# Kernel optimization log

Hardware: AMD Instinct MI355X
Metric: run time of the kernel (lower is better)

Reference implementation:

```python
"""Hybrid decoder trunk: DEPTH layers of parallel-branch token mixing plus a SwiGLU FFN.

Each layer computes:
  u   = RMSNorm(x)
  P   = u @ W_in                       single combined projection, columns split into
        [attn q|k|v, retention q|k|v|g, conv B|C|x, 3 branch gates]
  A   = sliding-window GQA (window 128, per-head sinks, partial rotary) -> 512 wide
  R   = multi-scale retention (chunkwise recurrent, per-head decay) -> 512 wide
  C   = short gated conv  B * conv3(C * x)                          -> 512 wide
  y_i = branch_i @ W_branch[i]  (each to D_MODEL)
  m   = sum_i sigmoid(gate_i) * y_i ; x = x + m @ W_out
  x   = x + SwiGLU(RMSNorm(x))
then a final RMSNorm.

Inputs: x (BATCH, SEQ, D_MODEL) float32 plus per-layer stacked weights.
Output: (BATCH, SEQ, D_MODEL).
"""
import jax, jax.numpy as jnp
from jax import lax
import numpy as np

D_MODEL = 1024
BATCH = 8
SEQ = 2048
DEPTH = 4

ATTN_Q_HEADS = 8
ATTN_KV_HEADS = 2
ATTN_HEAD_DIM = 64
ATTN_GROUP = ATTN_Q_HEADS // ATTN_KV_HEADS
WINDOW = 128
ATTN_BLOCK = 128
ROPE_THETA = 500000.0
ROPE_DIM = ATTN_HEAD_DIM // 4

RET_HEADS = 4
RET_QK_DIM = 64
RET_V_DIM = 128
RET_CHUNK = 128
RET_ROPE_THETA = 10000.0

CONV_CH = 512
CONV_WIDTH = 3

N_BRANCH = 3
BRANCH_W = 512

D_FF = ((8 * D_MODEL // 3 + 255) // 256) * 256

EPS = 1e-6

COL_SIZES = [
    ATTN_Q_HEADS * ATTN_HEAD_DIM,
    ATTN_KV_HEADS * ATTN_HEAD_DIM,
    ATTN_KV_HEADS * ATTN_HEAD_DIM,
    RET_HEADS * RET_QK_DIM,
    RET_HEADS * RET_QK_DIM,
    RET_HEADS * RET_V_DIM,
    RET_HEADS * RET_V_DIM,
    CONV_CH,
    CONV_CH,
    CONV_CH,
    N_BRANCH * D_MODEL,
]
D_IN = int(sum(COL_SIZES))
SPLIT_POINTS = [int(v) for v in np.cumsum(COL_SIZES)[:-1]]


def rms_norm(x, g):
    x32 = x.astype(jnp.float32)
    y = x32 * lax.rsqrt(jnp.mean(x32 * x32, axis=-1, keepdims=True) + EPS)
    return (y * g.astype(jnp.float32)).astype(x.dtype)


def rotary(x, rot_dim, theta):
    """Half-split rotary on the first rot_dim dims of x: (B, S, H, Dh)."""
    seq = x.shape[1]
    half = rot_dim // 2
    inv = theta ** (-jnp.arange(half, dtype=jnp.float32) / half)
    ang = jnp.arange(seq, dtype=jnp.float32)[:, None] * inv[None, :]
    cos = jnp.cos(ang)[None, :, None, :]
    sin = jnp.sin(ang)[None, :, None, :]
    xr = x[..., :rot_dim].astype(jnp.float32)
    x1, x2 = xr[..., :half], xr[..., half:]
    rot = jnp.concatenate([x1 * cos - x2 * sin, x2 * cos + x1 * sin], axis=-1)
    return jnp.concatenate([rot.astype(x.dtype), x[..., rot_dim:]], axis=-1)


def swa_attention(q, k, v, sinks):
    """Causal sliding-window GQA with per-head sink logits, banded 128-blocks.
    q: (B,S,Hq*Dh), k,v: (B,S,Hkv*Dh), sinks: (Hq,). Returns (B,S,Hq*Dh)."""
    b, s, _ = q.shape
    nb = s // ATTN_BLOCK
    dt = q.dtype
    q = rotary(q.reshape(b, s, ATTN_Q_HEADS, ATTN_HEAD_DIM), ROPE_DIM, ROPE_THETA)
    k = rotary(k.reshape(b, s, ATTN_KV_HEADS, ATTN_HEAD_DIM), ROPE_DIM, ROPE_THETA)
    v = v.reshape(b, s, ATTN_KV_HEADS, ATTN_HEAD_DIM)
    qb = (q.astype(jnp.float32) * ATTN_HEAD_DIM ** -0.5).reshape(
        b, nb, ATTN_BLOCK, ATTN_KV_HEADS, ATTN_GROUP, ATTN_HEAD_DIM)
    pad = ((0, 0), (ATTN_BLOCK, 0), (0, 0), (0, 0))
    kp = jnp.pad(k, pad).astype(jnp.float32).reshape(b, nb + 1, ATTN_BLOCK, ATTN_KV_HEADS, ATTN_HEAD_DIM)
    vp = jnp.pad(v, pad).astype(jnp.float32).reshape(b, nb + 1, ATTN_BLOCK, ATTN_KV_HEADS, ATTN_HEAD_DIM)
    kw = jnp.concatenate([kp[:, :-1], kp[:, 1:]], axis=2)
    vw = jnp.concatenate([vp[:, :-1], vp[:, 1:]], axis=2)
    qi = jnp.arange(ATTN_BLOCK)[:, None]
    kj = jnp.arange(2 * ATTN_BLOCK)[None, :]
    diff = ATTN_BLOCK + qi - kj
    n_idx = jnp.arange(nb)[:, None, None]
    kpos = (n_idx - 1) * ATTN_BLOCK + kj[None]
    mask = (diff[None] >= 0) & (diff[None] < WINDOW) & (kpos >= 0)
    scores = jnp.einsum('bnqhgd,bnkhd->bnhgqk', qb, kw)
    scores = jnp.where(mask[None, :, None, None], scores, -jnp.inf)
    sink = sinks.astype(jnp.float32).reshape(1, 1, ATTN_KV_HEADS, ATTN_GROUP, 1, 1)
    m = jnp.maximum(jnp.max(scores, axis=-1, keepdims=True), sink)
    p = jnp.exp(scores - m)
    denom = jnp.sum(p, axis=-1, keepdims=True) + jnp.exp(sink - m)
    p = p / denom
    out = jnp.einsum('bnhgqk,bnkhd->bnqhgd', p, vw)
    return out.reshape(b, s, ATTN_Q_HEADS * ATTN_HEAD_DIM).astype(dt)


def retention(q, k, v, g):
    """Multi-scale retention, chunkwise-recurrent form, followed by per-head
    RMS group norm and swish gate. q,k: (B,S,H*dk), v,g: (B,S,H*dv)."""
    b, s, _ = q.shape
    nc = s // RET_CHUNK
    dt = q.dtype
    q = rotary(q.reshape(b, s, RET_HEADS, RET_QK_DIM), RET_QK_DIM, RET_ROPE_THETA)
    k = rotary(k.reshape(b, s, RET_HEADS, RET_QK_DIM), RET_QK_DIM, RET_ROPE_THETA)
    qc = q.astype(jnp.float32).reshape(b, nc, RET_CHUNK, RET_HEADS, RET_QK_DIM)
    kc = (k.astype(jnp.float32) * RET_QK_DIM ** -0.5).reshape(b, nc, RET_CHUNK, RET_HEADS, RET_QK_DIM)
    vc = v.astype(jnp.float32).reshape(b, nc, RET_CHUNK, RET_HEADS, RET_V_DIM)
    log_gamma = jnp.log1p(-jnp.exp2(-(5.0 + jnp.arange(RET_HEADS, dtype=jnp.float32))))
    idx = jnp.arange(RET_CHUNK, dtype=jnp.float32)
    rel = idx[:, None] - idx[None, :]
    dmask = jnp.exp(jnp.where(rel[None] >= 0, log_gamma[:, None, None] * rel[None], -jnp.inf))
    att = jnp.einsum('bnqhd,bnkhd->bnhqk', qc, kc) * dmask[None, None]
    inner = jnp.einsum('bnhqk,bnkhe->bnqhe', att, vc)
    zeta = jnp.exp(log_gamma[:, None] * (RET_CHUNK - 1.0 - idx)[None])
    xi = jnp.exp(log_gamma[:, None] * (idx + 1.0)[None])
    chunk_decay = jnp.exp(log_gamma * RET_CHUNK)[None, :, None, None]
    kv = jnp.einsum('bnkhd,hk,bnkhe->nbhde', kc, zeta, vc)

    def step(state, kv_n):
        return chunk_decay * state + kv_n, state

    _, state_prev = lax.scan(step, jnp.zeros((b, RET_HEADS, RET_QK_DIM, RET_V_DIM), jnp.float32), kv)
    cross = jnp.einsum('bnqhd,hq,nbhde->bnqhe', qc, xi, state_prev)
    y = (inner + cross).reshape(b, s, RET_HEADS, RET_V_DIM)
    y = y * lax.rsqrt(jnp.mean(y * y, axis=-1, keepdims=True) + EPS)
    out = jax.nn.silu(g.reshape(b, s, RET_HEADS, RET_V_DIM).astype(jnp.float32)) * y
    return out.reshape(b, s, RET_HEADS * RET_V_DIM).astype(dt)


def short_conv(gate_b, gate_c, xv, w):
    """B * causal_depthwise_conv3(C * x). inputs (B,S,CONV_CH), w (3, CONV_CH)."""
    u = gate_c * xv
    y = lax.conv_general_dilated(
        u, w.astype(u.dtype)[:, None, :], window_strides=(1,),
        padding=[(CONV_WIDTH - 1, 0)], dimension_numbers=('NWC', 'WIO', 'NWC'),
        feature_group_count=CONV_CH)
    return gate_b * y


def token_mixer(u, w_in_l, sinks_l, conv_w_l, w_branch_l, b_gate_l, w_out_l):
    b, s, _ = u.shape
    proj = u @ w_in_l
    (aq, ak, av, rq, rk, rv, rg, cb, cc, cx, gates) = jnp.split(proj, SPLIT_POINTS, axis=-1)
    ya = swa_attention(aq, ak, av, sinks_l)
    yr = retention(rq, rk, rv, rg)
    yc = short_conv(cb, cc, cx, conv_w_l)
    branches = jnp.stack([ya, yr, yc], axis=-2)
    branch_out = jnp.einsum('bsnc,ncd->bsnd', branches, w_branch_l)
    g = jax.nn.sigmoid(gates.reshape(b, s, N_BRANCH, D_MODEL) + b_gate_l)
    merged = jnp.sum(g * branch_out, axis=-2)
    return merged @ w_out_l


def swiglu(u, wg, wu, wd):
    return (jax.nn.silu(u @ wg) * (u @ wu)) @ wd


def setup_inputs(seed: int = 0) -> dict:
    key = jax.random.key(seed)
    ks = jax.random.split(key, 14)
    f32 = jnp.float32
    nrm = lambda k, shp, sc: jax.random.normal(k, shp, f32) * sc
    return {
        "x": nrm(ks[0], (BATCH, SEQ, D_MODEL), 1.0),
        "norm_mix": 1.0 + nrm(ks[1], (DEPTH, D_MODEL), 0.02),
        "w_in": nrm(ks[2], (DEPTH, D_MODEL, D_IN), D_MODEL ** -0.5),
        "attn_sinks": nrm(ks[3], (DEPTH, ATTN_Q_HEADS), 0.5),
        "conv_w": nrm(ks[4], (DEPTH, CONV_WIDTH, CONV_CH), CONV_WIDTH ** -0.5),
        "w_branch": nrm(ks[5], (DEPTH, N_BRANCH, BRANCH_W, D_MODEL), BRANCH_W ** -0.5),
        "b_gate": nrm(ks[6], (DEPTH, N_BRANCH, D_MODEL), 0.1),
        "w_out": nrm(ks[7], (DEPTH, D_MODEL, D_MODEL), D_MODEL ** -0.5),
        "norm_ffn": 1.0 + nrm(ks[8], (DEPTH, D_MODEL), 0.02),
        "w_ffn_gate": nrm(ks[9], (DEPTH, D_MODEL, D_FF), D_MODEL ** -0.5),
        "w_ffn_up": nrm(ks[10], (DEPTH, D_MODEL, D_FF), D_MODEL ** -0.5),
        "w_ffn_down": nrm(ks[11], (DEPTH, D_FF, D_MODEL), D_FF ** -0.5),
        "norm_final": 1.0 + nrm(ks[12], (D_MODEL,), 0.02),
    }


def reference(x, norm_mix, w_in, attn_sinks, conv_w, w_branch, b_gate, w_out,
              norm_ffn, w_ffn_gate, w_ffn_up, w_ffn_down, norm_final):
    h = x
    for layer in range(DEPTH):
        u = rms_norm(h, norm_mix[layer])
        h = h + token_mixer(u, w_in[layer], attn_sinks[layer], conv_w[layer],
                            w_branch[layer], b_gate[layer], w_out[layer])
        u = rms_norm(h, norm_ffn[layer])
        h = h + swiglu(u, w_ffn_gate[layer], w_ffn_up[layer], w_ffn_down[layer])
    return rms_norm(h, norm_final)
```

## Files before the change

### kernel.hip

```cpp
#include <hip/hip_runtime.h>
#include <cstdio>
#include <cstdint>

#define LAS __attribute__((address_space(3)))
#define GAS __attribute__((address_space(1)))
typedef unsigned short bf16_t;
typedef short bf16x8 __attribute__((ext_vector_type(8)));
typedef float f32x4 __attribute__((ext_vector_type(4)));
typedef float f32x2 __attribute__((ext_vector_type(2)));
typedef unsigned u32x4 __attribute__((ext_vector_type(4)));
typedef unsigned u32x2 __attribute__((ext_vector_type(2)));
typedef __bf16 bf16x2_t __attribute__((ext_vector_type(2)));

constexpr int BATCH = 8, SEQ = 2048, DM = 1024, M = BATCH * SEQ, DEPTH = 4, DFF = 2816, DIN = 6912;
constexpr int PW = 3328;
constexpr int XW = 2560;
constexpr int NIN = 3840;
constexpr int NGU = 2 * DFF;
constexpr int KC = 1536;
constexpr float EPS = 1e-6f;
constexpr float LOG2E = 1.4426950408889634f;
constexpr float QSCALE = 0.18033688011112042f;

constexpr size_t MiB = 1u << 20;
constexpr size_t WS_CTL = 0, CTL_ZERO_BYTES = 65536;
constexpr size_t WS_SS = 376 * MiB;
constexpr size_t WS_TABA = 2 * MiB;
constexpr size_t WS_TABR = 2 * MiB + 131072;
constexpr size_t WS_W = 4 * MiB;
constexpr size_t WL_IN = 0, WL_C = 7864320, WL_OUT = 17301504, WL_GU = 19398656, WL_D = 30932992, WL_SIZE = 36700160;
constexpr size_t WS_X = 144 * MiB;
constexpr size_t WS_P = 224 * MiB;
constexpr size_t WS_MACC = WS_P, WS_MB = WS_P + 64 * MiB, WS_FF = WS_P;
constexpr size_t WS_GS = 328 * MiB;
constexpr size_t WS_KV = 360 * MiB;
constexpr size_t WS_END = 386 * MiB;
static_assert(WS_W + DEPTH * WL_SIZE <= WS_X, "weights");
static_assert((size_t)M * XW * 2 <= 80 * MiB && (size_t)M * PW * 2 <= 104 * MiB && (size_t)M * DFF * 2 <= 104 * MiB, "buffers");

constexpr int RING_BYTES = 131072, LDS_BYTES = 147456, MISC_OFF = RING_BYTES + 320;

__device__ __forceinline__ unsigned pk2(float lo, float hi) { f32x2 v = {lo, hi}; bf16x2_t b = __builtin_convertvector(v, bf16x2_t); return __builtin_bit_cast(unsigned, b); }
__device__ __forceinline__ float bflo(unsigned u) { return __uint_as_float(u << 16); }
__device__ __forceinline__ float bfhi(unsigned u) { return __uint_as_float(u & 0xffff0000u); }
__device__ __forceinline__ float bf2f(bf16_t b) { return __uint_as_float((unsigned)b << 16); }
__device__ __forceinline__ float fsilu(float x) { return x * __builtin_amdgcn_rcpf(1.f + __builtin_amdgcn_exp2f(-x * LOG2E)); }
__device__ __forceinline__ float fsigm(float x) { return __builtin_amdgcn_rcpf(1.f + __builtin_amdgcn_exp2f(-x * LOG2E)); }

struct Args {
    const float* x; const float* norm_mix; const float* w_in; const float* sinks; const float* conv_w; const float* w_branch; const float* b_gate; const float* w_out;
    const float* norm_ffn; const float* w_g; const float* w_u; const float* w_d; const float* norm_final;
    float* out; unsigned char* ws; int ph_lo, ph_hi;
};
#define MK_SINGLE 1
namespace pg8 {
constexpr int BM = 256, BK = 64, HALF = 128, HTB = HALF * BK * 2  , STAGE_BYTES = 8 * HTB, NXCD = 8, WGM = 8;

__host__ __device__ __forceinline__ int lds_byte(int r, int c) { const int st = (r >> 4) * 2 + (c >> 5), rr = r & 15, cc = c & 31, ob = rr * 64 + cc * 2; return st * 1024 + (ob ^ (((ob >> 9) & 1) << 5)); }
__host__ __device__ __forceinline__ void stage_rc(int b, int& R, int& C) { const int st = b / 1024, sb = b % 1024, swz = sb ^ (((sb >> 9) & 1) << 5); R = (st >> 1) * 16 + swz / 64; C = (st & 1) * 32 + (swz % 64) / 2; }
__host__ __device__ __forceinline__ int perm32(int rho) { const int n = rho >> 4, i = rho & 15; return 8 * (i >> 2) + 4 * n + (i & 3); }

struct Unit { const char* A; const char* B; int nt, pm, pn, kind, aux; };

__device__ __forceinline__ void tile_of(int L, int nM, int nN, int& pm, int& pn) {
    const int nwg = nM * nN; int wgid = L;
    { const int q = nwg / NXCD, r = nwg % NXCD, xcd = wgid % NXCD, off = wgid / NXCD; wgid = (xcd < r ? xcd * (q + 1) : r * (q + 1) + (xcd - r) * q) + off; }
    const int nig = WGM * nN, gid = wgid / nig, fm = gid * WGM, gsz = (nM - fm) < WGM ? (nM - fm) : WGM;
    pm = fm + ((wgid % nig) % gsz); pn = (wgid % nig) / gsz;
}

template <class Epi, class Sched>
__device__ __forceinline__ void gemm_phase(LAS unsigned char* lds, const int lda, const int ldb, const Sched& S, const Epi& E, const int tid) {
    const int wid = __builtin_amdgcn_readfirstlane(tid >> 6), lane = tid & 63, wr = wid >> 2, wc = wid & 3, fr = lane & 15, fq = lane >> 4;
    unsigned voffA[2], voffB[2];
#pragma unroll
    for (int i = 0; i < 2; ++i) { int R, C; stage_rc(tid * 16 + i * 8192, R, C); const int Rb = (R & ~31) + perm32(R & 31);
        voffA[i] = (unsigned)(R * lda + C) * 2u; voffB[i] = (unsigned)(Rb * ldb + C) * 2u; }
    const size_t kstep = (size_t)(BK * 2);
    const size_t hstepA = (size_t)HALF * lda * 2, hstepB = (size_t)HALF * ldb * 2;
    const unsigned ldsw = (unsigned)wid * 1024u;
    const int aoff = lds_byte(wr * 64 + fr, fq * 8), boff = lds_byte(wc * 32 + fr, fq * 8);
#define PG8_SA(b, h) (((b) * 2 + (h)) * HTB)
#define PG8_SB(b, h) ((4 + (b) * 2 + (h)) * HTB)
#define PG8_STAGE(bufoff, gbase, voff) do { _Pragma("unroll") for (int _i = 0; _i < 2; ++_i) \
        __builtin_amdgcn_global_load_lds((const unsigned*)((const char*)(gbase) + (voff)[_i]), (LAS unsigned*)(lds + (bufoff) + ldsw + _i * 8192), 16, 0, 0); } while (0)
#define PG8_LDA(dst, b, h) do { _Pragma("unroll") for (int m = 0; m < 4; ++m) _Pragma("unroll") for (int k = 0; k < 2; ++k) dst[m][k] = *(const LAS bf16x8*)(lds + PG8_SA(b, h) + aoff + m * 2048 + k * 1024); } while (0)
#define PG8_LDB(dst, b, h) do { _Pragma("unroll") for (int n = 0; n < 2; ++n) _Pragma("unroll") for (int k = 0; k < 2; ++k) dst[n][k] = *(const LAS bf16x8*)(lds + PG8_SB(b, h) + boff + n * 2048 + k * 1024); } while (0)
#define PG8_MMA(ai, bj, At, Bt) do { __builtin_amdgcn_s_setprio(1); _Pragma("unroll") for (int m = 0; m < 4; ++m) _Pragma("unroll") for (int n = 0; n < 2; ++n) _Pragma("unroll") for (int k = 0; k < 2; ++k) \
        acc[ai][bj][m][n] = __builtin_amdgcn_mfma_f32_16x16x32_bf16(Bt[n][k], At[m][k], acc[ai][bj][m][n], 0, 0, 0); __builtin_amdgcn_s_setprio(0); } while (0)
#define PG8_WAIT_V(n) asm volatile("s_waitcnt vmcnt(" #n ")" ::: "memory")
#define PG8_WAIT_L(n) asm volatile("s_waitcnt lgkmcnt(" #n ")" ::: "memory")
#define PG8_BAR __builtin_amdgcn_s_barrier()
#define PG8_SCHED __builtin_amdgcn_sched_barrier(0)
    Unit cur, nxt; int ui = 0;
    if (!S.next(0, cur)) return;
    f32x4 acc[2][2][4][2];
#pragma unroll
    for (int a = 0; a < 2; ++a)
#pragma unroll
        for (int b = 0; b < 2; ++b)
#pragma unroll
            for (int m = 0; m < 4; ++m)
#pragma unroll
                for (int n = 0; n < 2; ++n) acc[a][b][m][n] = (f32x4){0.f, 0.f, 0.f, 0.f};
    bf16x8 At[4][2], B0[2][2], B1[2][2];
    const char* cA = cur.A; const char* cB = cur.B;
    PG8_STAGE(PG8_SB(0, 0), cB, voffB); PG8_STAGE(PG8_SB(0, 1), cB + hstepB, voffB); PG8_STAGE(PG8_SA(0, 0), cA, voffA); PG8_STAGE(PG8_SA(0, 1), cA + hstepA, voffA);
    if (wr == 1) PG8_BAR;
    PG8_WAIT_V(2); PG8_BAR;
    PG8_STAGE(PG8_SB(1, 0), cB + kstep, voffB); PG8_STAGE(PG8_SA(1, 0), cA + kstep, voffA); PG8_STAGE(PG8_SB(1, 1), cB + hstepB + kstep, voffB);
    PG8_WAIT_V(6); PG8_BAR;
    for (;;) {
        const bool has_next = S.next(ui + 1, nxt);
        const char* nA = has_next ? nxt.A : cA; const char* nB = has_next ? nxt.B : cB;
        const int nt = cur.nt;
        for (int t = 0; t < nt; t += 2) {
            const bool last = (t == nt - 2);
            const char* a1 = cA + (size_t)(t + 1) * kstep;
            const char* a2 = last ? nA : cA + (size_t)(t + 2) * kstep; const char* b2 = last ? nB : cB + (size_t)(t + 2) * kstep;
            const char* a3 = a2 + kstep; const char* b3 = b2 + kstep;
            PG8_LDB(B0, 0, 0); PG8_LDB(B1, 0, 1); PG8_SCHED; PG8_LDA(At, 0, 0); PG8_STAGE(PG8_SA(1, 1), a1 + hstepA, voffA);
            PG8_WAIT_V(8); PG8_WAIT_L(0); PG8_BAR; PG8_MMA(0, 0, At, B0); PG8_MMA(0, 1, At, B1); PG8_BAR; PG8_SCHED;
            PG8_LDA(At, 0, 1); PG8_STAGE(PG8_SB(0, 0), b2, voffB); PG8_STAGE(PG8_SB(0, 1), b2 + hstepB, voffB); PG8_STAGE(PG8_SA(0, 0), a2, voffA);
            PG8_WAIT_V(8); PG8_WAIT_L(0); PG8_BAR; PG8_MMA(1, 0, At, B0); PG8_MMA(1, 1, At, B1); PG8_BAR; PG8_SCHED;
            PG8_LDB(B0, 1, 0); PG8_LDB(B1, 1, 1); PG8_SCHED; PG8_LDA(At, 1, 0); PG8_STAGE(PG8_SA(0, 1), a2 + hstepA, voffA);
            PG8_WAIT_V(8); PG8_WAIT_L(0); PG8_BAR; PG8_MMA(0, 0, At, B0); PG8_MMA(0, 1, At, B1); PG8_BAR; PG8_SCHED;
            PG8_LDA(At, 1, 1); PG8_STAGE(PG8_SB(1, 0), b3, voffB); PG8_STAGE(PG8_SB(1, 1), b3 + hstepB, voffB); PG8_STAGE(PG8_SA(1, 0), a3, voffA);
            PG8_WAIT_V(8); PG8_WAIT_L(0); PG8_BAR; PG8_MMA(1, 0, At, B0); PG8_MMA(1, 1, At, B1); PG8_BAR; PG8_SCHED;
        }
        if (wr == 0) PG8_BAR;
        E(acc, cur, wr, wc, fr, fq, tid);
        if (!has_next) break;
#pragma unroll
        for (int a = 0; a < 2; ++a)
#pragma unroll
            for (int b = 0; b < 2; ++b)
#pragma unroll
                for (int m = 0; m < 4; ++m)
#pragma unroll
                    for (int n = 0; n < 2; ++n) acc[a][b][m][n] = (f32x4){0.f, 0.f, 0.f, 0.f};
        cur = nxt; cA = nA; cB = nB; ++ui;
        if (wr == 1) PG8_BAR;
    }
    PG8_WAIT_V(0);
    PG8_BAR;
#undef PG8_SA
#undef PG8_SB
#undef PG8_STAGE
#undef PG8_LDA
#undef PG8_LDB
#undef PG8_MMA
#undef PG8_WAIT_V
#undef PG8_WAIT_L
#undef PG8_BAR
#undef PG8_SCHED
}
}
namespace pg8 {
#ifndef EPIC_TEST
#define EPIC_TEST(x) (x)
#endif
__device__ __forceinline__ float row_rstd(const float* ss, int row) {
    const f32x4* p = (const f32x4*)(ss + (size_t)row * 16); const f32x4 a = p[0], b = p[1], c = p[2], d = p[3];
    const float s = ((a[0] + a[1]) + (a[2] + a[3])) + ((b[0] + b[1]) + (b[2] + b[3])) + (((c[0] + c[1]) + (c[2] + c[3])) + ((d[0] + d[1]) + (d[2] + d[3])));
    return rsqrtf(s * (1.f / DM) + EPS);
}
enum { K_IN = 0, K_GATE = 1, K_BRANCH = 2, K_RES = 3, K_GU = 4 };

__device__ __forceinline__ f32x4 rot4(f32x4 v, f32x4 t) { return (f32x4){v[0] * t[0] - v[1] * t[1], v[1] * t[0] + v[0] * t[1], v[2] * t[2] - v[3] * t[3], v[3] * t[2] + v[2] * t[3]}; }

struct EpiIn {
    bf16_t* P; const float* ss; const f32x4* tabA; const f32x4* tabR;
    __device__ __forceinline__ void operator()(const f32x4 (&acc)[2][2][4][2], const Unit& u, int wr, int wc, int fr, int fq, int tid) const {
        asm volatile("" : "+v"(fr), "+v"(fq));
        const int pn = u.pn;
        const int cw = wc * 32 + 8 * fq;
        const int p0 = (wc & 1) * 32 + 8 * fq;
#pragma unroll
        for (int ai = 0; ai < 2; ++ai)
#pragma unroll
            for (int m = 0; m < 4; ++m) {
                const int row = u.pm * 256 + ai * 128 + wr * 64 + m * 16 + fr;
                const float rstd = row_rstd(ss, row);
                const int pos = row & (SEQ - 1);
#pragma unroll
                for (int bj = 0; bj < 2; ++bj) {
                    f32x4 v0 = acc[ai][bj][m][0] * rstd, v1 = acc[ai][bj][m][1] * rstd;
                    const int gc = pn * 256 + bj * 128 + cw;
                    if (pn >= 11) {
                        u32x2 w; w.x = pk2(v0[0] * v0[1], v0[2] * v0[3]); w.y = pk2(v1[0] * v1[1], v1[2] * v1[3]);
                        *(u32x2*)(P + (size_t)row * PW + 2816 + ((gc - 2816) >> 1)) = w;
                    } else {
                        if (pn < 2 || (pn == 2 && bj == 0)) {
                            if (p0 < 16) {
                                const f32x4 t0 = tabA[pos * 4 + (p0 >> 2)], t1 = tabA[pos * 4 + (p0 >> 2) + 1];
                                v0 = rot4(v0, t0); v1 = rot4(v1, t1);
                            }
                            if (pn < 2) { v0 = v0 * QSCALE; v1 = v1 * QSCALE; }
                        } else if (pn == 3 || pn == 4) {
                            const f32x4 t0 = tabR[pos * 16 + (p0 >> 2)], t1 = tabR[pos * 16 + (p0 >> 2) + 1];
                            v0 = rot4(v0, t0); v1 = rot4(v1, t1);
                            if (pn == 4) { v0 = v0 * 0.125f; v1 = v1 * 0.125f; }
                        } else if (pn == 7 || pn == 8) {
#pragma unroll
                            for (int j = 0; j < 4; ++j) { v0[j] = fsilu(v0[j]); v1[j] = fsilu(v1[j]); }
                        }
                        u32x4 w; w.x = pk2(v0[0], v0[1]); w.y = pk2(v0[2], v0[3]); w.z = pk2(v1[0], v1[1]); w.w = pk2(v1[2], v1[3]);
                        *(u32x4*)(P + (size_t)row * PW + gc) = w;
                    }
                }
            }
    }
};

struct EpiC {
    const float* ss; const float* bg; u32x4* Gs; f32x4* macc; bf16_t* mb;
    __device__ __forceinline__ void operator()(const f32x4 (&acc)[2][2][4][2], const Unit& u, int wr, int wc, int fr, int fq, int tid) const {
        asm volatile("" : "+v"(fr), "+v"(fq), "+v"(tid));
        const int cw = u.pn * 256 + wc * 32 + 8 * fq;
        if (EPIC_TEST(u.kind == K_GATE)) {
            const float* b = bg + u.aux * DM + cw;
#pragma unroll
            for (int ai = 0; ai < 2; ++ai)
#pragma unroll
                for (int m = 0; m < 4; ++m) {
                    const int row = u.pm * 256 + ai * 128 + wr * 64 + m * 16 + fr;
                    const float rstd = row_rstd(ss, row);
#pragma unroll
                    for (int bj = 0; bj < 2; ++bj) {
                        f32x4 v0 = acc[ai][bj][m][0] * rstd + *(const f32x4*)(b + bj * 128), v1 = acc[ai][bj][m][1] * rstd + *(const f32x4*)(b + bj * 128 + 4);
#pragma unroll
                        for (int j = 0; j < 4; ++j) { v0[j] = fsigm(v0[j]); v1[j] = fsigm(v1[j]); }
                        u32x4 w; w.x = pk2(v0[0], v0[1]); w.y = pk2(v0[2], v0[3]); w.z = pk2(v1[0], v1[1]); w.w = pk2(v1[2], v1[3]);
                        Gs[((ai * 4 + m) * 2 + bj) * 512 + tid] = w;
                    }
                    asm volatile("" ::: "memory");
                }
        } else {
            const int br = u.aux;
#pragma unroll
            for (int ai = 0; ai < 2; ++ai)
#pragma unroll
                for (int m = 0; m < 4; ++m) {
                    const int row = u.pm * 256 + ai * 128 + wr * 64 + m * 16 + fr;
#pragma unroll
                    for (int bj = 0; bj < 2; ++bj) {
                        const int idx = (ai * 4 + m) * 2 + bj;
                        const u32x4 g = Gs[idx * 512 + tid];
                        f32x4 v0 = acc[ai][bj][m][0] * (f32x4){bflo(g.x), bfhi(g.x), bflo(g.y), bfhi(g.y)};
                        f32x4 v1 = acc[ai][bj][m][1] * (f32x4){bflo(g.z), bfhi(g.z), bflo(g.w), bfhi(g.w)};
                        if (br > 0) { v0 = v0 + macc[(idx * 2) * 512 + tid]; v1 = v1 + macc[(idx * 2 + 1) * 512 + tid]; }
                        if (br < 2) { macc[(idx * 2) * 512 + tid] = v0; macc[(idx * 2 + 1) * 512 + tid] = v1; }
                        else { u32x4 w; w.x = pk2(v0[0], v0[1]); w.y = pk2(v0[2], v0[3]); w.z = pk2(v1[0], v1[1]); w.w = pk2(v1[2], v1[3]);
                               *(u32x4*)(mb + (size_t)row * DM + bj * 128 + cw) = w; }
                    }
                    asm volatile("" ::: "memory");
                }
        }
    }
};

struct EpiRes {
    const float* rin; float* H; bf16_t* hb; float* ssout;
    __device__ __forceinline__ void operator()(const f32x4 (&acc)[2][2][4][2], const Unit& u, int wr, int wc, int fr, int fq, int tid) const {
        asm volatile("" : "+v"(fr), "+v"(fq));
        const int cw = u.pn * 256 + wc * 32 + 8 * fq;
#pragma unroll
        for (int ai = 0; ai < 2; ++ai)
#pragma unroll
            for (int m = 0; m < 4; ++m) {
                const int row = u.pm * 256 + ai * 128 + wr * 64 + m * 16 + fr;
                float s = 0.f;
#pragma unroll
                for (int bj = 0; bj < 2; ++bj) {
                    const size_t o = (size_t)row * DM + bj * 128 + cw;
                    const f32x4 v0 = acc[ai][bj][m][0] + *(const f32x4*)(rin + o), v1 = acc[ai][bj][m][1] + *(const f32x4*)(rin + o + 4);
                    *(f32x4*)(H + o) = v0; *(f32x4*)(H + o + 4) = v1;
                    u32x4 w; w.x = pk2(v0[0], v0[1]); w.y = pk2(v0[2], v0[3]); w.z = pk2(v1[0], v1[1]); w.w = pk2(v1[2], v1[3]);
                    *(u32x4*)(hb + (size_t)row * XW + bj * 128 + cw) = w;
                    s += (v0[0] * v0[0] + v0[1] * v0[1]) + (v0[2] * v0[2] + v0[3] * v0[3]) + (v1[0] * v1[0] + v1[1] * v1[1]) + (v1[2] * v1[2] + v1[3] * v1[3]);
                }
                s += __shfl_xor(s, 16); s += __shfl_xor(s, 32);
                if (fq == 0) ssout[(size_t)row * 16 + u.pn * 4 + wc] = s;
            }
    }
};

struct EpiGU {
    const float* ss; bf16_t* ff;
    __device__ __forceinline__ void operator()(const f32x4 (&acc)[2][2][4][2], const Unit& u, int wr, int wc, int fr, int fq, int tid) const {
        asm volatile("" : "+v"(fr), "+v"(fq));
        const int cj = u.pn * 128 + wc * 16 + 4 * fq;
#pragma unroll
        for (int ai = 0; ai < 2; ++ai)
#pragma unroll
            for (int m = 0; m < 4; ++m) {
                const int row = u.pm * 256 + ai * 128 + wr * 64 + m * 16 + fr;
                const float rstd = row_rstd(ss, row);
#pragma unroll
                for (int bj = 0; bj < 2; ++bj) {
                    const f32x4 v0 = acc[ai][bj][m][0] * rstd, v1 = acc[ai][bj][m][1] * rstd;
                    u32x2 w; w.x = pk2(fsilu(v0[0]) * v0[1], fsilu(v0[2]) * v0[3]); w.y = pk2(fsilu(v1[0]) * v1[1], fsilu(v1[2]) * v1[3]);
                    *(u32x2*)(ff + (size_t)row * DFF + bj * 64 + cj) = w;
                }
            }
    }
};

struct SchedPlain {
    const char* A; const char* B; int lda, ldb, nt, nM, nN, G, c, kind;
    __device__ __forceinline__ bool next(int i, Unit& u) const {
        const int L = i * G + c; if (L >= nM * nN) return false;
        tile_of(L, nM, nN, u.pm, u.pn);
        u.A = A + (size_t)u.pm * 256 * lda * 2; u.B = B + (size_t)u.pn * 256 * ldb * 2; u.nt = nt; u.kind = kind; u.aux = 0; return true;
    }
};
struct SchedC {
    const char* X; const char* Wc; int G, c;
    __device__ __forceinline__ bool next(int i, Unit& u) const {
        const int j = i / 6, sub = i - 6 * j, L = j * G + c; if (L >= 64 * 4) return false;
        tile_of(L, 64, 4, u.pm, u.pn);
        const int br = sub >> 1; const bool gate = !(sub & 1);
        u.A = X + (size_t)u.pm * 256 * XW * 2 + (gate ? 0 : (1024 + 512 * br) * 2);
        u.B = Wc + (size_t)br * (1024 * KC * 2) + (size_t)u.pn * 256 * KC * 2 + (gate ? 0 : 1024 * 2);
        u.nt = gate ? 16 : 8; u.kind = gate ? K_GATE : K_BRANCH; u.aux = br; return true;
    }
};
}
__device__ const double INV_A[8] = {0.15915494309189535, 0.03086376340470123, 0.005985185712713705, 0.001160663641240061, 0.00022507907903927653, 4.364795279280289e-05, 8.464330808241401e-06, 1.6414262627950345e-06};
__device__ const double INV_R[32] = {0.15915494309189535, 0.11934937021124886, 0.08949940160889101, 0.06711508300522726, 0.050329212104487035, 0.03774158471741977, 0.0283021958306234, 0.02122365276477766,
    0.015915494309189534, 0.011934937021124886, 0.008949940160889102, 0.006711508300522725, 0.005032921210448704, 0.003774158471741977, 0.00283021958306234, 0.0021223652764777662,
    0.0015915494309189536, 0.0011934937021124885, 0.0008949940160889102, 0.0006711508300522726, 0.0005032921210448703, 0.00037741584717419774, 0.00028302195830623395, 0.0002122365276477766,
    0.00015915494309189535, 0.00011934937021124886, 8.949940160889102e-05, 6.711508300522725e-05, 5.0329212104487035e-05, 3.774158471741978e-05, 2.8302195830623396e-05, 2.122365276477766e-05};
__device__ __forceinline__ float lg_gamma(int h) { return h == 0 ? -0.04580368961312479f : h == 1 ? -0.02272007650008353f : h == 2 ? -0.011315313227834146f : -0.005646563141142062f; }
__device__ __forceinline__ float ex2(float x) { return __builtin_amdgcn_exp2f(x); }
__device__ __forceinline__ float wave_sum(float v) {
#pragma unroll
    for (int o = 1; o < 64; o <<= 1) v += __shfl_xor(v, o);
    return v;
}
#define LDS_WAIT() asm volatile("s_waitcnt lgkmcnt(0)" ::: "memory")

__device__ __forceinline__ int src_in(int n) {
    if (n < 640) { const int p = n & 63; return (p < 16) ? (n & ~63) + ((p & 1) ? 8 + (p >> 1) : (p >> 1)) : n; }
    if (n < 768) return n;
    if (n < 1280) { const int p = n & 63; return (n & ~63) + ((p & 1) ? 32 + (p >> 1) : (p >> 1)); }
    if (n < 2816) return n;
    const int j = (n - 2816) >> 1; return (n & 1) ? 3328 + j : 2816 + j;
}
__device__ __forceinline__ void cvt_item(const float* wcol, size_t ldw, const float* scale, bf16_t* dst, int ld, int k0, LAS float* scr, int lane) {
#pragma unroll 8
    for (int i = 0; i < 32; ++i) { const int kk = 2 * i + (lane >> 5); float v = wcol[(size_t)(k0 + kk) * ldw]; if (scale) v *= scale[k0 + kk]; scr[kk * 33 + (lane & 31)] = v; }
    LDS_WAIT(); asm volatile("" ::: "memory");
    const int c = lane & 7;
#pragma unroll
    for (int j = 0; j < 4; ++j) { const int n = (lane >> 3) + 8 * j; const LAS float* s = scr + (8 * c) * 33 + n;
        u32x4 o; o.x = pk2(s[0 * 33], s[1 * 33]); o.y = pk2(s[2 * 33], s[3 * 33]); o.z = pk2(s[4 * 33], s[5 * 33]); o.w = pk2(s[6 * 33], s[7 * 33]);
        *(u32x4*)(dst + (size_t)n * ld + k0 + 8 * c) = o; }
    LDS_WAIT(); asm volatile("" ::: "memory");
}
constexpr int CV_J0 = 1920, CV_J1 = 1536, CV_J2 = 768, CV_J3 = 512, CV_J4 = 2816, CV_J5 = 1408, CV_PER_LAYER = CV_J0 + CV_J1 + CV_J2 + CV_J3 + CV_J4 + CV_J5;
__device__ __forceinline__ void phase_prologue(const Args& a, LAS unsigned char* lds, int G, const int tid) {
    const int lane = tid & 63, wave = tid >> 6;
    const int gw = blockIdx.x * 8 + wave, NGW = G * 8;
    LAS float* scr = (LAS float*)(lds + wave * 16384);
    const int ln = lane & 31;
    for (int it = gw; it < DEPTH * CV_PER_LAYER; it += NGW) {
        const int l = it / CV_PER_LAYER; int r = it - l * CV_PER_LAYER;
        bf16_t* Wl = (bf16_t*)(a.ws + WS_W + (size_t)l * WL_SIZE);
        if (r < CV_J0) { const int kb = r / 120, nb = r % 120, n = nb * 32 + ln;
            cvt_item(a.w_in + (size_t)l * DM * DIN + src_in(n), DIN, a.norm_mix + l * DM, Wl + WL_IN / 2 + (size_t)nb * 32 * DM, DM, kb * 64, scr, lane); continue; } r -= CV_J0;
        if (r < CV_J1) { const int kb = r / 96, nb = r % 96, n = nb * 32 + ln;
            cvt_item(a.w_in + (size_t)l * DM * DIN + 3840 + n, DIN, a.norm_mix + l * DM, Wl + WL_C / 2 + (size_t)nb * 32 * KC, KC, kb * 64, scr, lane); continue; } r -= CV_J1;
        if (r < CV_J2) { const int kb = r / 96, nb = r % 96, n = nb * 32 + ln, i = n >> 10;
            cvt_item(a.w_branch + ((size_t)(l * 3 + i) * 512) * DM + (n & 1023), DM, nullptr, Wl + WL_C / 2 + (size_t)nb * 32 * KC + 1024, KC, kb * 64, scr, lane); continue; } r -= CV_J2;
        if (r < CV_J3) { const int kb = r / 32, nb = r % 32, n = nb * 32 + ln;
            cvt_item(a.w_out + (size_t)l * DM * DM + n, DM, nullptr, Wl + WL_OUT / 2 + (size_t)nb * 32 * DM, DM, kb * 64, scr, lane); continue; } r -= CV_J3;
        if (r < CV_J4) { const int kb = r / 176, nb = r % 176, n = nb * 32 + ln;
            cvt_item(((n & 1) ? a.w_u : a.w_g) + (size_t)l * DM * DFF + (n >> 1), DFF, a.norm_ffn + l * DM, Wl + WL_GU / 2 + (size_t)nb * 32 * DM, DM, kb * 64, scr, lane); continue; } r -= CV_J4;
        { const int kb = r / 32, nb = r % 32, n = nb * 32 + ln;
            cvt_item(a.w_d + (size_t)l * DFF * DM + n, DM, nullptr, Wl + WL_D / 2 + (size_t)nb * 32 * DFF, DFF, kb * 64, scr, lane); }
    }
    bf16_t* X = (bf16_t*)(a.ws + WS_X); float* ss = (float*)(a.ws + WS_SS);
    for (int row = gw; row < M; row += NGW) {
        const f32x4* xr = (const f32x4*)(a.x + (size_t)row * DM) + lane; float s = 0.f;
#pragma unroll
        for (int j = 0; j < 4; ++j) { const f32x4 v = xr[64 * j]; s += (v[0] * v[0] + v[1] * v[1]) + (v[2] * v[2] + v[3] * v[3]);
            u32x2 w; w.x = pk2(v[0], v[1]); w.y = pk2(v[2], v[3]); *(u32x2*)(X + (size_t)row * XW + (64 * j + lane) * 4) = w; }
        s = wave_sum(s); if (lane < 16) ss[(size_t)row * 16 + lane] = (lane == 0) ? s : 0.f;
    }
    const int gt = blockIdx.x * 512 + tid, NT = G * 512;
    f32x2* tabA = (f32x2*)(a.ws + WS_TABA); f32x2* tabR = (f32x2*)(a.ws + WS_TABR);
    for (int i = gt; i < SEQ * 8; i += NT) { double rev = (double)(i >> 3) * INV_A[i & 7]; rev -= __builtin_floor(rev); const float r = (float)rev; tabA[i] = (f32x2){__builtin_amdgcn_cosf(r), __builtin_amdgcn_sinf(r)}; }
    for (int i = gt; i < SEQ * 32; i += NT) { double rev = (double)(i >> 5) * INV_R[i & 31]; rev -= __builtin_floor(rev); const float r = (float)rev; tabR[i] = (f32x2){__builtin_amdgcn_cosf(r), __builtin_amdgcn_sinf(r)}; }
}

__device__ __forceinline__ void attn_naive(LAS unsigned char* lds, const bf16_t* P, bf16_t* X, const float* sinks, int unit, const int tid) {
    const int b = unit >> 5, n = (unit >> 1) & 15, g = unit & 1;
    LAS bf16_t* Ks = (LAS bf16_t*)lds; LAS bf16_t* Vs = Ks + 256 * 72;
    const long row0 = (long)b * SEQ + n * 128 - 128;
    for (int c = tid; c < 2048; c += 512) {
        const int key = c >> 3, ch = c & 7; u32x4 kv = {0u, 0u, 0u, 0u}, vv = {0u, 0u, 0u, 0u};
        if (n > 0 || key >= 128) { const bf16_t* src = P + (size_t)(row0 + key) * PW + g * 64 + ch * 8; kv = *(const u32x4*)(src + 512); vv = *(const u32x4*)(src + 640); }
        *(LAS u32x4*)(Ks + key * 72 + ch * 8) = kv; *(LAS u32x4*)(Vs + key * 72 + ch * 8) = vv;
    }
    __syncthreads();
    const int r = tid & 127, hq = g * 4 + (tid >> 7);
    const size_t qrow = (size_t)b * SEQ + n * 128 + r;
    float q[64], o[64];
    { const u32x4* qp = (const u32x4*)(P + qrow * PW + hq * 64);
#pragma unroll
      for (int c = 0; c < 8; ++c) { const u32x4 w = qp[c]; q[8 * c] = bflo(w.x); q[8 * c + 1] = bfhi(w.x); q[8 * c + 2] = bflo(w.y); q[8 * c + 3] = bfhi(w.y); q[8 * c + 4] = bflo(w.z); q[8 * c + 5] = bfhi(w.z); q[8 * c + 6] = bflo(w.w); q[8 * c + 7] = bfhi(w.w); } }
#pragma unroll
    for (int d = 0; d < 64; ++d) o[d] = 0.f;
    float mx = sinks[hq] * LOG2E, l = 1.f;
    for (int j = 0; j < 128; ++j) {
        const int kt = r + 1 + j; const bool valid = (n > 0) || (kt >= 128);
        const LAS u32x4* kp = (const LAS u32x4*)(Ks + kt * 72);
        float s = 0.f;
#pragma unroll
        for (int c = 0; c < 8; ++c) { const u32x4 w = kp[c];
            s += q[8 * c] * bflo(w.x) + q[8 * c + 1] * bfhi(w.x) + q[8 * c + 2] * bflo(w.y) + q[8 * c + 3] * bfhi(w.y) + q[8 * c + 4] * bflo(w.z) + q[8 * c + 5] * bfhi(w.z) + q[8 * c + 6] * bflo(w.w) + q[8 * c + 7] * bfhi(w.w); }
        s = valid ? s : -INFINITY;
        const float mn = fmaxf(mx, s), sc = ex2(mx - mn), p = ex2(s - mn);
        l = l * sc + p; mx = mn;
        const LAS u32x4* vp = (const LAS u32x4*)(Vs + kt * 72);
#pragma unroll
        for (int c = 0; c < 8; ++c) { const u32x4 w = vp[c];
            o[8 * c] = o[8 * c] * sc + p * bflo(w.x); o[8 * c + 1] = o[8 * c + 1] * sc + p * bfhi(w.x); o[8 * c + 2] = o[8 * c + 2] * sc + p * bflo(w.y); o[8 * c + 3] = o[8 * c + 3] * sc + p * bfhi(w.y);
            o[8 * c + 4] = o[8 * c + 4] * sc + p * bflo(w.z); o[8 * c + 5] = o[8 * c + 5] * sc + p * bfhi(w.z); o[8 * c + 6] = o[8 * c + 6] * sc + p * bflo(w.w); o[8 * c + 7] = o[8 * c + 7] * sc + p * bfhi(w.w); }
    }
    const float il = 1.f / l;
    u32x4* op = (u32x4*)(X + qrow * XW + 1024 + hq * 64);
#pragma unroll
    for (int c = 0; c < 8; ++c) { u32x4 w; w.x = pk2(o[8 * c] * il, o[8 * c + 1] * il); w.y = pk2(o[8 * c + 2] * il, o[8 * c + 3] * il); w.z = pk2(o[8 * c + 4] * il, o[8 * c + 5] * il); w.w = pk2(o[8 * c + 6] * il, o[8 * c + 7] * il); op[c] = w; }
    __syncthreads();
}

__device__ __forceinline__ void kv_naive(LAS unsigned char* lds, const bf16_t* P, float* kv, int unit, const int tid) {
    const int b = unit >> 6, h = (unit >> 4) & 3, n = unit & 15;
    LAS float* kz = (LAS float*)lds; LAS float* vs = kz + 128 * 64;
    const size_t rowc = (size_t)b * SEQ + n * 128; const float lg = lg_gamma(h);
    for (int i = tid; i < 128 * 8; i += 512) { const int tok = i >> 3, ch = i & 7; const u32x4 w = *(const u32x4*)(P + (rowc + tok) * PW + 1024 + h * 64 + ch * 8); const float z = ex2((float)(127 - tok) * lg);
        LAS float* d = kz + tok * 64 + ch * 8; d[0] = bflo(w.x) * z; d[1] = bfhi(w.x) * z; d[2] = bflo(w.y) * z; d[3] = bfhi(w.y) * z; d[4] = bflo(w.z) * z; d[5] = bfhi(w.z) * z; d[6] = bflo(w.w) * z; d[7] = bfhi(w.w) * z; }
    for (int i = tid; i < 128 * 16; i += 512) { const int tok = i >> 4, ch = i & 15; const u32x4 w = *(const u32x4*)(P + (rowc + tok) * PW + 1280 + h * 128 + ch * 8);
        LAS float* d = vs + tok * 128 + ch * 8; d[0] = bflo(w.x); d[1] = bfhi(w.x); d[2] = bflo(w.y); d[3] = bfhi(w.y); d[4] = bflo(w.z); d[5] = bfhi(w.z); d[6] = bflo(w.w); d[7] = bfhi(w.w); }
    __syncthreads();
    const int e = tid & 127, d0 = (tid >> 7) * 16;
    float acc[16];
#pragma unroll
    for (int dd = 0; dd < 16; ++dd) acc[dd] = 0.f;
    for (int tok = 0; tok < 128; ++tok) { const float vv = vs[tok * 128 + e];
#pragma unroll
        for (int dd = 0; dd < 16; ++dd) acc[dd] += kz[tok * 64 + d0 + dd] * vv; }
#pragma unroll
    for (int dd = 0; dd < 16; ++dd) kv[((size_t)unit * 64 + d0 + dd) * 128 + e] = acc[dd];
    __syncthreads();
}

__device__ __forceinline__ void ret_naive(LAS unsigned char* lds, const bf16_t* P, const float* kv, bf16_t* X, int unit, const int tid) {
    const int b = unit >> 6, h = (unit >> 4) & 3, n = unit & 15;
    LAS float* St = (LAS float*)lds;
    LAS bf16_t* qs = (LAS bf16_t*)(lds + 32768);
    LAS bf16_t* ks = (LAS bf16_t*)(lds + 49152);
    LAS bf16_t* vs = (LAS bf16_t*)(lds + 65536);
    const size_t rowc = (size_t)b * SEQ + n * 128; const float lg = lg_gamma(h);
    { const int e = tid & 127, d0 = (tid >> 7) * 16; float s[16];
#pragma unroll
      for (int dd = 0; dd < 16; ++dd) s[dd] = 0.f;
      for (int j = 0; j < n; ++j) { const float w = ex2((float)((n - 1 - j) * 128) * lg); const float* kj = kv + ((size_t)(unit - n + j) * 64 + d0) * 128 + e;
#pragma unroll
          for (int dd = 0; dd < 16; ++dd) s[dd] += w * kj[dd * 128]; }
#pragma unroll
      for (int dd = 0; dd < 16; ++dd) St[(d0 + dd) * 128 + e] = s[dd]; }
    for (int i = tid; i < 128 * 8; i += 512) { const int tok = i >> 3, ch = i & 7; const bf16_t* src = P + (rowc + tok) * PW + h * 64 + ch * 8;
        *(LAS u32x4*)(qs + tok * 64 + ch * 8) = *(const u32x4*)(src + 768); *(LAS u32x4*)(ks + tok * 64 + ch * 8) = *(const u32x4*)(src + 1024); }
    for (int i = tid; i < 128 * 16; i += 512) { const int tok = i >> 4, ch = i & 15; *(LAS u32x4*)(vs + tok * 128 + ch * 8) = *(const u32x4*)(P + (rowc + tok) * PW + 1280 + h * 128 + ch * 8); }
    __syncthreads();
    const int r = tid >> 2, e0 = (tid & 3) * 32;
    float q[64], y[32];
    { const LAS u32x4* qp = (const LAS u32x4*)(qs + r * 64);
#pragma unroll
      for (int c = 0; c < 8; ++c) { const u32x4 w = qp[c]; q[8 * c] = bflo(w.x); q[8 * c + 1] = bfhi(w.x); q[8 * c + 2] = bflo(w.y); q[8 * c + 3] = bfhi(w.y); q[8 * c + 4] = bflo(w.z); q[8 * c + 5] = bfhi(w.z); q[8 * c + 6] = bflo(w.w); q[8 * c + 7] = bfhi(w.w); } }
#pragma unroll
    for (int ee = 0; ee < 32; ++ee) y[ee] = 0.f;
#pragma unroll 2
    for (int d = 0; d < 64; ++d) { const float qd = bf2f(qs[r * 64 + d]); const LAS f32x4* sp = (const LAS f32x4*)(St + d * 128 + e0);
#pragma unroll
        for (int c = 0; c < 8; ++c) { const f32x4 sv = sp[c]; y[4 * c] += qd * sv[0]; y[4 * c + 1] += qd * sv[1]; y[4 * c + 2] += qd * sv[2]; y[4 * c + 3] += qd * sv[3]; } }
    { const float xi = ex2((float)(r + 1) * lg);
#pragma unroll
      for (int ee = 0; ee < 32; ++ee) y[ee] *= xi; }
    const int rmax = (tid | 63) >> 2;
    for (int kk = 0; kk <= rmax; ++kk) {
        const LAS u32x4* kp = (const LAS u32x4*)(ks + kk * 64);
        float s = 0.f;
#pragma unroll
        for (int c = 0; c < 8; ++c) { const u32x4 w = kp[c];
            s += q[8 * c] * bflo(w.x) + q[8 * c + 1] * bfhi(w.x) + q[8 * c + 2] * bflo(w.y) + q[8 * c + 3] * bfhi(w.y) + q[8 * c + 4] * bflo(w.z) + q[8 * c + 5] * bfhi(w.z) + q[8 * c + 6] * bflo(w.w) + q[8 * c + 7] * bfhi(w.w); }
        const float aw = (kk <= r) ? s * ex2((float)(r - kk) * lg) : 0.f;
        const LAS u32x4* vp = (const LAS u32x4*)(vs + kk * 128 + e0);
#pragma unroll
        for (int c = 0; c < 4; ++c) { const u32x4 w = vp[c];
            y[8 * c] += aw * bflo(w.x); y[8 * c + 1] += aw * bfhi(w.x); y[8 * c + 2] += aw * bflo(w.y); y[8 * c + 3] += aw * bfhi(w.y); y[8 * c + 4] += aw * bflo(w.z); y[8 * c + 5] += aw * bfhi(w.z); y[8 * c + 6] += aw * bflo(w.w); y[8 * c + 7] += aw * bfhi(w.w); }
    }
    float sq = 0.f;
#pragma unroll
    for (int ee = 0; ee < 32; ++ee) sq += y[ee] * y[ee];
    sq += __shfl_xor(sq, 1); sq += __shfl_xor(sq, 2);
    const float rs = rsqrtf(sq * (1.f / 128.f) + EPS);
    const u32x4* gp = (const u32x4*)(P + (rowc + r) * PW + 1792 + h * 128 + e0);
    u32x4* op = (u32x4*)(X + (rowc + r) * XW + 1536 + h * 128 + e0);
#pragma unroll
    for (int c = 0; c < 4; ++c) { const u32x4 gw = gp[c]; u32x4 w;
        w.x = pk2(y[8 * c] * rs * bflo(gw.x), y[8 * c + 1] * rs * bfhi(gw.x)); w.y = pk2(y[8 * c + 2] * rs * bflo(gw.y), y[8 * c + 3] * rs * bfhi(gw.y));
        w.z = pk2(y[8 * c + 4] * rs * bflo(gw.z), y[8 * c + 5] * rs * bfhi(gw.z)); w.w = pk2(y[8 * c + 6] * rs * bflo(gw.w), y[8 * c + 7] * rs * bfhi(gw.w)); op[c] = w; }
    __syncthreads();
}

__device__ __forceinline__ void conv_all(const bf16_t* P, const float* cw, bf16_t* X, int G, const int tid) {
    const int gt = blockIdx.x * 512 + tid, NT = G * 512;
    for (int i = gt; i < M * 64; i += NT) {
        const int row = i >> 6, ch = i & 63, t = row & (SEQ - 1);
        const bf16_t* p = P + (size_t)row * PW + ch * 8;
        const u32x4 cb = *(const u32x4*)(p + 2304), u0 = *(const u32x4*)(p + 2816);
        u32x4 u1 = {0u, 0u, 0u, 0u}, u2 = {0u, 0u, 0u, 0u};
        if (t >= 1) u1 = *(const u32x4*)(p + 2816 - PW);
        if (t >= 2) u2 = *(const u32x4*)(p + 2816 - 2 * PW);
        const f32x4 w0a = *(const f32x4*)(cw + ch * 8), w0b = *(const f32x4*)(cw + ch * 8 + 4), w1a = *(const f32x4*)(cw + 512 + ch * 8), w1b = *(const f32x4*)(cw + 512 + ch * 8 + 4),
                    w2a = *(const f32x4*)(cw + 1024 + ch * 8), w2b = *(const f32x4*)(cw + 1024 + ch * 8 + 4);
        u32x4 o;
        o.x = pk2(bflo(cb.x) * (w0a[0] * bflo(u2.x) + w1a[0] * bflo(u1.x) + w2a[0] * bflo(u0.x)), bfhi(cb.x) * (w0a[1] * bfhi(u2.x) + w1a[1] * bfhi(u1.x) + w2a[1] * bfhi(u0.x)));
        o.y = pk2(bflo(cb.y) * (w0a[2] * bflo(u2.y) + w1a[2] * bflo(u1.y) + w2a[2] * bflo(u0.y)), bfhi(cb.y) * (w0a[3] * bfhi(u2.y) + w1a[3] * bfhi(u1.y) + w2a[3] * bfhi(u0.y)));
        o.z = pk2(bflo(cb.z) * (w0b[0] * bflo(u2.z) + w1b[0] * bflo(u1.z) + w2b[0] * bflo(u0.z)), bfhi(cb.z) * (w0b[1] * bfhi(u2.z) + w1b[1] * bfhi(u1.z) + w2b[1] * bfhi(u0.z)));
        o.w = pk2(bflo(cb.w) * (w0b[2] * bflo(u2.w) + w1b[2] * bflo(u1.w) + w2b[2] * bflo(u0.w)), bfhi(cb.w) * (w0b[3] * bfhi(u2.w) + w1b[3] * bfhi(u1.w) + w2b[3] * bfhi(u0.w)));
        *(u32x4*)(X + (size_t)row * XW + 2048 + ch * 8) = o;
    }
}

__device__ __forceinline__ void final_norm(float* H, const float* ss, const float* g, int G, const int tid) {
    const int lane = tid & 63, gw = blockIdx.x * 8 + (tid >> 6), NGW = G * 8;
    for (int row = gw; row < M; row += NGW) {
        const float rstd = pg8::row_rstd(ss, row);
        f32x4* hr = (f32x4*)(H + (size_t)row * DM) + lane; const f32x4* gr = (const f32x4*)g + lane;
#pragma unroll
        for (int j = 0; j < 4; ++j) hr[64 * j] = hr[64 * j] * rstd * gr[64 * j];
    }
}
typedef float f32x16 __attribute__((ext_vector_type(16)));
#define MFMA32(a, b, c) __builtin_amdgcn_mfma_f32_32x32x16_bf16((a), (b), (c), 0, 0, 0)
__device__ __forceinline__ int crow(int i, int hh) { return (i & 3) + 8 * (i >> 2) + 4 * hh; }
__device__ __forceinline__ bf16x8 pack8(const f32x16& v, int s) {
    u32x4 t; t.x = pk2(v[8 * s], v[8 * s + 1]); t.y = pk2(v[8 * s + 2], v[8 * s + 3]); t.z = pk2(v[8 * s + 4], v[8 * s + 5]); t.w = pk2(v[8 * s + 6], v[8 * s + 7]);
    return __builtin_bit_cast(bf16x8, t);
}
__device__ __forceinline__ bf16x8 join8(u32x2 a, u32x2 b) { u32x4 t = {a.x, a.y, b.x, b.y}; return __builtin_bit_cast(bf16x8, t); }
__device__ __forceinline__ void tr_store8(LAS unsigned* T32, int pitch32, int c0, int p, u32x4 w0, u32x4 w1) {
    LAS unsigned* t = T32 + c0 * pitch32 + p;
    t[0 * pitch32] = (w0.x & 0xffffu) | (w1.x << 16); t[1 * pitch32] = (w0.x >> 16) | (w1.x & 0xffff0000u);
    t[2 * pitch32] = (w0.y & 0xffffu) | (w1.y << 16); t[3 * pitch32] = (w0.y >> 16) | (w1.y & 0xffff0000u);
    t[4 * pitch32] = (w0.z & 0xffffu) | (w1.z << 16); t[5 * pitch32] = (w0.z >> 16) | (w1.z & 0xffff0000u);
    t[6 * pitch32] = (w0.w & 0xffffu) | (w1.w << 16); t[7 * pitch32] = (w0.w >> 16) | (w1.w & 0xffff0000u);
}

__device__ __forceinline__ void attn_mfma(LAS unsigned char* lds, const bf16_t* P, bf16_t* X, const float* sinks, int unit, const int tid) {
    const int lane = tid & 63, wid = __builtin_amdgcn_readfirstlane(tid >> 6), r32 = lane & 31, hh = lane >> 5;
    const int b = unit >> 5, n = (unit >> 1) & 15, g = unit & 1;
    LAS bf16_t* Ks = (LAS bf16_t*)lds;
    LAS bf16_t* Vt = Ks + 256 * 72;
    const long row0 = (long)b * SEQ + n * 128 - 128;
    for (int c = tid; c < 2048; c += 512) {
        const int key = c >> 3, ch = c & 7; u32x4 kv = {0u, 0u, 0u, 0u};
        if (n > 0 || key >= 128) kv = *(const u32x4*)(P + (size_t)(row0 + key) * PW + 512 + g * 64 + ch * 8);
        *(LAS u32x4*)(Ks + key * 72 + ch * 8) = kv;
    }
    for (int it = tid; it < 1024; it += 512) {
        const int kp = it & 127, ch = it >> 7; u32x4 w0 = {0u, 0u, 0u, 0u}, w1 = {0u, 0u, 0u, 0u};
        if (n > 0 || kp >= 64) { const bf16_t* src = P + (size_t)(row0 + 2 * kp) * PW + 640 + g * 64 + ch * 8; w0 = *(const u32x4*)src; w1 = *(const u32x4*)(src + PW); }
        tr_store8((LAS unsigned*)Vt, 130, ch * 8, kp, w0, w1);
    }
    __syncthreads();
    const int hq = g * 4 + (wid >> 1);
    const float sink2 = sinks[hq] * LOG2E;
    for (int pass = 0; pass < 2; ++pass) {
        const int r0 = (wid & 1) * 64 + pass * 32;
        const size_t qrow = (size_t)b * SEQ + n * 128 + r0 + r32;
        bf16x8 qf[4];
        { const bf16_t* qp = P + qrow * PW + hq * 64 + 8 * hh;
#pragma unroll
          for (int s = 0; s < 4; ++s) qf[s] = *(const bf16x8*)(qp + 16 * s); }
        f32x16 S[5];
#pragma unroll
        for (int j = 0; j < 5; ++j) {
#pragma unroll
            for (int i = 0; i < 16; ++i) S[j][i] = 0.f;
            const LAS bf16_t* kp = Ks + (r0 + 32 * j + r32) * 72 + 8 * hh;
#pragma unroll
            for (int s = 0; s < 4; ++s) S[j] = MFMA32(*(const LAS bf16x8*)(kp + 16 * s), qf[s], S[j]);
        }
#pragma unroll
        for (int i = 0; i < 16; ++i) { const int c = crow(i, hh); if (c <= r32) S[0][i] = -INFINITY; if (c > r32) S[4][i] = -INFINITY; }
        if (n == 0) {
#pragma unroll
            for (int j = 0; j < 4; ++j) if (r0 + 32 * j < 128) {
#pragma unroll
                for (int i = 0; i < 16; ++i) S[j][i] = -INFINITY; }
        }
        float mx = sink2;
#pragma unroll
        for (int j = 0; j < 5; ++j)
#pragma unroll
            for (int i = 0; i < 16; ++i) mx = fmaxf(mx, S[j][i]);
        mx = fmaxf(mx, __shfl_xor(mx, 32));
        float l = 0.f;
#pragma unroll
        for (int j = 0; j < 5; ++j)
#pragma unroll
            for (int i = 0; i < 16; ++i) { const float p = ex2(S[j][i] - mx); S[j][i] = p; l += p; }
        l += __shfl_xor(l, 32);
        l += ex2(sink2 - mx);
        f32x16 o[2];
#pragma unroll
        for (int i = 0; i < 16; ++i) { o[0][i] = 0.f; o[1][i] = 0.f; }
#pragma unroll
        for (int j = 0; j < 5; ++j)
#pragma unroll
            for (int s = 0; s < 2; ++s) {
                const bf16x8 pf = pack8(S[j], s);
#pragma unroll
                for (int dt = 0; dt < 2; ++dt) {
                    const LAS bf16_t* vp = Vt + (32 * dt + r32) * 260 + r0 + 32 * j + 16 * s + 4 * hh;
                    o[dt] = MFMA32(join8(*(const LAS u32x2*)vp, *(const LAS u32x2*)(vp + 8)), pf, o[dt]);
                }
            }
        const float il = 1.f / l;
        bf16_t* op = X + qrow * XW + 1024 + hq * 64 + 4 * hh;
#pragma unroll
        for (int dt = 0; dt < 2; ++dt)
#pragma unroll
            for (int g4 = 0; g4 < 4; ++g4) { u32x2 w; w.x = pk2(o[dt][4 * g4] * il, o[dt][4 * g4 + 1] * il); w.y = pk2(o[dt][4 * g4 + 2] * il, o[dt][4 * g4 + 3] * il);
                *(u32x2*)(op + 32 * dt + 8 * g4) = w; }
    }
    __syncthreads();
}

__device__ __forceinline__ void kv_mfma(LAS unsigned char* lds, const bf16_t* P, float* kvT, int unit, const int tid) {
    const int lane = tid & 63, wid = __builtin_amdgcn_readfirstlane(tid >> 6), r32 = lane & 31, hh = lane >> 5;
    const int b = unit >> 6, h = (unit >> 4) & 3, n = unit & 15;
    LAS bf16_t* Kt = (LAS bf16_t*)lds;
    LAS bf16_t* Vt = Kt + 64 * 136;
    const size_t rowc = (size_t)b * SEQ + n * 128; const float lg = lg_gamma(h);
    { const int tp = tid & 63, ch = tid >> 6;
      const bf16_t* src = P + (rowc + 2 * tp) * PW + 1024 + h * 64 + ch * 8; const u32x4 w0 = *(const u32x4*)src, w1 = *(const u32x4*)(src + PW);
      const float z0 = ex2((float)(127 - 2 * tp) * lg), z1 = ex2((float)(126 - 2 * tp) * lg);
      LAS unsigned* t = (LAS unsigned*)Kt + (ch * 8) * 68 + tp;
      t[0 * 68] = pk2(bflo(w0.x) * z0, bflo(w1.x) * z1); t[1 * 68] = pk2(bfhi(w0.x) * z0, bfhi(w1.x) * z1); t[2 * 68] = pk2(bflo(w0.y) * z0, bflo(w1.y) * z1); t[3 * 68] = pk2(bfhi(w0.y) * z0, bfhi(w1.y) * z1);
      t[4 * 68] = pk2(bflo(w0.z) * z0, bflo(w1.z) * z1); t[5 * 68] = pk2(bfhi(w0.z) * z0, bfhi(w1.z) * z1); t[6 * 68] = pk2(bflo(w0.w) * z0, bflo(w1.w) * z1); t[7 * 68] = pk2(bfhi(w0.w) * z0, bfhi(w1.w) * z1); }
    for (int it = tid; it < 1024; it += 512) {
        const int tp = it & 63, ch = it >> 6; const bf16_t* src = P + (rowc + 2 * tp) * PW + 1280 + h * 128 + ch * 8;
        tr_store8((LAS unsigned*)Vt, 68, ch * 8, tp, *(const u32x4*)src, *(const u32x4*)(src + PW));
    }
    __syncthreads();
    const int et = wid >> 1, dt = wid & 1;
    f32x16 acc;
#pragma unroll
    for (int i = 0; i < 16; ++i) acc[i] = 0.f;
    const LAS bf16_t* ap = Vt + (32 * et + r32) * 136 + 8 * hh; const LAS bf16_t* bp = Kt + (32 * dt + r32) * 136 + 8 * hh;
#pragma unroll
    for (int s = 0; s < 8; ++s) acc = MFMA32(*(const LAS bf16x8*)(ap + 16 * s), *(const LAS bf16x8*)(bp + 16 * s), acc);
    float* o = kvT + ((size_t)unit * 128 + 32 * et) * 64 + 32 * dt + r32;
#pragma unroll
    for (int i = 0; i < 16; ++i) o[crow(i, hh) * 64] = acc[i];
    __syncthreads();
}

__device__ __forceinline__ void ret_mfma(LAS unsigned char* lds, const bf16_t* P, const float* kvT, bf16_t* X, int unit, const int tid) {
    const int lane = tid & 63, wid = __builtin_amdgcn_readfirstlane(tid >> 6), r32 = lane & 31, hh = lane >> 5;
    const int b = unit >> 6, h = (unit >> 4) & 3, n = unit & 15;
    LAS bf16_t* St = (LAS bf16_t*)lds;
    LAS bf16_t* Ks = St + 128 * 72;
    LAS bf16_t* Vt = Ks + 128 * 72;
    LAS float* ssq = (LAS float*)(Vt + 128 * 136);
    const size_t rowc = (size_t)b * SEQ + n * 128; const float lg = lg_gamma(h);
    { const int e = tid >> 2, d0 = (tid & 3) * 16; f32x4 s[4];
#pragma unroll
      for (int k = 0; k < 4; ++k) s[k] = (f32x4){0.f, 0.f, 0.f, 0.f};
      for (int j = 0; j < n; ++j) { const float w = ex2((float)((n - 1 - j) * 128) * lg); const f32x4* kj = (const f32x4*)(kvT + ((size_t)(unit - n + j) * 128 + e) * 64 + d0);
#pragma unroll
          for (int k = 0; k < 4; ++k) s[k] = s[k] + kj[k] * w; }
      u32x4 w0, w1; w0.x = pk2(s[0][0], s[0][1]); w0.y = pk2(s[0][2], s[0][3]); w0.z = pk2(s[1][0], s[1][1]); w0.w = pk2(s[1][2], s[1][3]);
      w1.x = pk2(s[2][0], s[2][1]); w1.y = pk2(s[2][2], s[2][3]); w1.z = pk2(s[3][0], s[3][1]); w1.w = pk2(s[3][2], s[3][3]);
      *(LAS u32x4*)(St + e * 72 + d0) = w0; *(LAS u32x4*)(St + e * 72 + d0 + 8) = w1; }
    for (int c = tid; c < 1024; c += 512) { const int key = c >> 3, ch = c & 7; *(LAS u32x4*)(Ks + key * 72 + ch * 8) = *(const u32x4*)(P + (rowc + key) * PW + 1024 + h * 64 + ch * 8); }
    for (int it = tid; it < 1024; it += 512) {
        const int tp = it & 63, ch = it >> 6; const bf16_t* src = P + (rowc + 2 * tp) * PW + 1280 + h * 128 + ch * 8;
        tr_store8((LAS unsigned*)Vt, 68, ch * 8, tp, *(const u32x4*)src, *(const u32x4*)(src + PW));
    }
    __syncthreads();
    const int rb = wid >> 1, eh = wid & 1;
    const size_t qrow = rowc + 32 * rb + r32;
    bf16x8 qf[4];
    { const bf16_t* qp = P + qrow * PW + 768 + h * 64 + 8 * hh;
#pragma unroll
      for (int s = 0; s < 4; ++s) qf[s] = *(const bf16x8*)(qp + 16 * s); }
    f32x16 o[2];
#pragma unroll
    for (int i = 0; i < 16; ++i) { o[0][i] = 0.f; o[1][i] = 0.f; }
#pragma unroll
    for (int et = 0; et < 2; ++et) { const LAS bf16_t* sp = St + (64 * eh + 32 * et + r32) * 72 + 8 * hh;
#pragma unroll
        for (int s = 0; s < 4; ++s) o[et] = MFMA32(*(const LAS bf16x8*)(sp + 16 * s), qf[s], o[et]); }
    { const float xi = ex2((float)(32 * rb + r32 + 1) * lg);
#pragma unroll
      for (int i = 0; i < 16; ++i) { o[0][i] *= xi; o[1][i] *= xi; } }
    for (int kt = 0; kt <= rb; ++kt) {
        f32x16 S;
#pragma unroll
        for (int i = 0; i < 16; ++i) S[i] = 0.f;
        const LAS bf16_t* kp = Ks + (32 * kt + r32) * 72 + 8 * hh;
#pragma unroll
        for (int s = 0; s < 4; ++s) S = MFMA32(*(const LAS bf16x8*)(kp + 16 * s), qf[s], S);
#pragma unroll
        for (int i = 0; i < 16; ++i) { const int diff = 32 * (rb - kt) + r32 - crow(i, hh); S[i] = diff >= 0 ? S[i] * ex2((float)diff * lg) : 0.f; }
#pragma unroll
        for (int s = 0; s < 2; ++s) {
            const bf16x8 pf = pack8(S, s);
#pragma unroll
            for (int et = 0; et < 2; ++et) {
                const LAS bf16_t* vp = Vt + (64 * eh + 32 * et + r32) * 136 + 32 * kt + 16 * s + 4 * hh;
                o[et] = MFMA32(join8(*(const LAS u32x2*)vp, *(const LAS u32x2*)(vp + 8)), pf, o[et]);
            }
        }
    }
    float sq = 0.f;
#pragma unroll
    for (int i = 0; i < 16; ++i) sq += o[0][i] * o[0][i] + o[1][i] * o[1][i];
    sq += __shfl_xor(sq, 32);
    if (hh == 0) ssq[eh * 128 + 32 * rb + r32] = sq;
    __syncthreads();
    const float rs = rsqrtf((ssq[32 * rb + r32] + ssq[128 + 32 * rb + r32]) * (1.f / 128.f) + EPS);
    const bf16_t* gp = P + qrow * PW + 1792 + h * 128 + 64 * eh + 4 * hh;
    bf16_t* op = X + qrow * XW + 1536 + h * 128 + 64 * eh + 4 * hh;
#pragma unroll
    for (int et = 0; et < 2; ++et)
#pragma unroll
        for (int g4 = 0; g4 < 4; ++g4) { const u32x2 gw = *(const u32x2*)(gp + 32 * et + 8 * g4); u32x2 w;
            w.x = pk2(o[et][4 * g4] * rs * bflo(gw.x), o[et][4 * g4 + 1] * rs * bfhi(gw.x)); w.y = pk2(o[et][4 * g4 + 2] * rs * bflo(gw.y), o[et][4 * g4 + 3] * rs * bfhi(gw.y));
            *(u32x2*)(op + 32 * et + 8 * g4) = w; }
    __syncthreads();
}
#define XB_TMO      128
#define XB_XCNT(j)  (256  + 64 * (j))
#define XB_XSUB(j)  (1280 + 64 * (j))
#define XB_XGEN(j)  (2304 + 64 * (j))
#define XB_TOP      3328
#define XB_TOPGEN   3392
#define XCD_BAR_WORDS 3456
#define XB_SPIN_CAP (1u << 18)
__device__ __forceinline__ unsigned xb_ld(unsigned* p)              { return __hip_atomic_load(p, __ATOMIC_RELAXED, __HIP_MEMORY_SCOPE_AGENT); }
__device__ __forceinline__ unsigned xb_add(unsigned* p, unsigned v) { return __hip_atomic_fetch_add(p, v, __ATOMIC_RELAXED, __HIP_MEMORY_SCOPE_AGENT); }
__device__ __forceinline__ unsigned xb_xcc_id() { return (unsigned)__builtin_amdgcn_s_getreg((3 << 11) | 20) & 0xFu; }
#define XB_SPIN(cond, bar) do { unsigned _sp = 0; while (cond) { __builtin_amdgcn_s_sleep(1); \
    if ((++_sp & 255u) == 0u) { if (xb_ld(&(bar)[XB_TMO])) break; if (_sp > XB_SPIN_CAP) { atomicAdd(&(bar)[XB_TMO], 1u); break; } } } } while (0)
struct XcdBarrier { unsigned* bar; unsigned x; volatile LAS unsigned* st; };
__device__ __forceinline__ XcdBarrier xcd_barrier_post(unsigned* bar, volatile LAS unsigned* st) {
    XcdBarrier b; b.bar = bar; b.x = xb_xcc_id(); b.st = st;
    if (threadIdx.x == 0) (void)xb_add(&bar[XB_XCNT(b.x)], 1u);
    return b;
}
__device__ __forceinline__ void xcd_barrier_complete(unsigned* bar, unsigned x, unsigned& nloc, unsigned& nx) {
    const unsigned G = gridDim.x * gridDim.y * gridDim.z;
    unsigned sum, cnt, mine, sp = 0u;
    for (;;) {
        sum = 0u; cnt = 0u; mine = 0u;
#pragma unroll
        for (unsigned j = 0; j < 16; ++j) { const unsigned c = xb_ld(&bar[XB_XCNT(j)]); sum += c; cnt += (c > 0u) ? 1u : 0u; mine = (j == x) ? c : mine; }
        if (sum == G) break;
        __builtin_amdgcn_s_sleep(1);
        if ((++sp & 255u) == 0u) { if (xb_ld(&bar[XB_TMO])) break; if (sp > XB_SPIN_CAP) { atomicAdd(&bar[XB_TMO], 1u); break; } }
    }
    nloc = mine > 0u ? mine : 1u; nx = cnt > 0u ? cnt : 1u;
}
__device__ __forceinline__ void xcd_barrier(const XcdBarrier& b) {
    asm volatile("s_waitcnt vmcnt(0)" ::: "memory");
    __syncthreads();
    if (threadIdx.x == 0) {
        unsigned* bar = b.bar;
        __builtin_amdgcn_s_waitcnt(0);
        unsigned nloc = b.st[0], nx = b.st[1];
        if (nloc == 0u) { xcd_barrier_complete(bar, b.x, nloc, nx); b.st[0] = nloc; b.st[1] = nx; }
        const unsigned old = xb_add(&bar[XB_XSUB(b.x)], 1u);
        const unsigned gen = old / nloc;
        if (old + 1u == (gen + 1u) * nloc) {
            __builtin_amdgcn_fence(__ATOMIC_RELEASE, "agent");
            asm volatile("s_waitcnt vmcnt(0)" ::: "memory");
            const unsigned og = xb_add(&bar[XB_TOP], 1u);
            const unsigned tg = og / nx;
            if (og + 1u == (tg + 1u) * nx) xb_add(&bar[XB_TOPGEN], 1u);
            else XB_SPIN(xb_ld(&bar[XB_TOPGEN]) == tg, bar);
            __builtin_amdgcn_fence(__ATOMIC_ACQUIRE, "agent");
            xb_add(&bar[XB_XGEN(b.x)], 1u);
            asm volatile("s_waitcnt vmcnt(0)" ::: "memory");
        } else {
            XB_SPIN(xb_ld(&bar[XB_XGEN(b.x)]) == gen, bar);
            __builtin_amdgcn_fence(__ATOMIC_ACQUIRE, "agent");
            asm volatile("s_waitcnt vmcnt(0)" ::: "memory");
        }
    }
    __syncthreads();
}

constexpr int NPH = 30;
#ifndef PHM
#define PHM 0x1ff
#endif
#ifndef MIX_NAIVE
#define MIX_NAIVE 0
#endif
#ifndef DBLM
#define DBLM 0
#endif
__global__ void __launch_bounds__(512, 2) mk_fwd(Args a) {
    extern __shared__ __attribute__((aligned(16))) unsigned char lds_raw[];
    LAS unsigned char* lds = (LAS unsigned char*)lds_raw;
    const int G = gridDim.x, c = blockIdx.x;
    volatile LAS unsigned* MISC = (volatile LAS unsigned*)(lds + MISC_OFF);
    if (threadIdx.x < 32) MISC[threadIdx.x] = 0u;
    __syncthreads();
    unsigned* ctl = (unsigned*)(a.ws + WS_CTL);
    XcdBarrier bar; bar.bar = ctl + 4096; bar.x = 0; bar.st = nullptr;
    const bool multi = (a.ph_hi - a.ph_lo) > 1;
    if (multi) bar = xcd_barrier_post(ctl + 4096, MISC + 8);

    bf16_t* X = (bf16_t*)(a.ws + WS_X); bf16_t* P = (bf16_t*)(a.ws + WS_P); float* ss = (float*)(a.ws + WS_SS);
    float* kvb = (float*)(a.ws + WS_KV);
    for (int ph = a.ph_lo; ph < a.ph_hi; ++ph) {
        const int kind_ = (ph == 0) ? 0 : (ph == NPH - 1) ? 1 : 2 + (ph - 1) % 7;
        for (int rep_ = 0; rep_ < (((DBLM >> kind_) & 1) ? 2 : 1); ++rep_) {
        if (rep_) __syncthreads();
        int tid = threadIdx.x; asm volatile("" : "+v"(tid));
        if (ph == 0) { if (PHM & 1) phase_prologue(a, lds, G, tid); }
        else if (ph == NPH - 1) { if (PHM & 2) final_norm(a.out, ss + (size_t)8 * M * 16, a.norm_final, G, tid); }
        else {
            const int l = (ph - 1) / 7, sub = (ph - 1) % 7;
            const char* Wl = (const char*)(a.ws + WS_W + (size_t)l * WL_SIZE);
            if (sub == 0 && (PHM & 4)) {
                pg8::SchedPlain S{(const char*)X, Wl + WL_IN, XW, DM, DM / 64, M / 256, NIN / 256, G, c, pg8::K_IN};
                pg8::EpiIn E{P, ss + (size_t)(2 * l) * M * 16, (const f32x4*)(a.ws + WS_TABA), (const f32x4*)(a.ws + WS_TABR)};
                pg8::gemm_phase(lds, XW, DM, S, E, tid);
            } else if (sub == 1 && (PHM & 8)) {
#if MIX_NAIVE & 1
                for (int u = c; u < 256; u += G) attn_naive(lds, P, X, a.sinks + l * 8, u, tid);
#else
                for (int u = c; u < 256; u += G) attn_mfma(lds, P, X, a.sinks + l * 8, u, tid);
#endif
#if MIX_NAIVE & 2
                for (int u = c; u < 512; u += G) kv_naive(lds, P, kvb, u, tid);
#else
                for (int u = c; u < 512; u += G) kv_mfma(lds, P, kvb, u, tid);
#endif
                conv_all(P, a.conv_w + l * 3 * 512, X, G, tid);
            } else if (sub == 2 && (PHM & 16)) {
#if MIX_NAIVE & 2
                for (int u = c; u < 512; u += G) ret_naive(lds, P, kvb, X, u, tid);
#else
                for (int u = c; u < 512; u += G) ret_mfma(lds, P, kvb, X, u, tid);
#endif
            } else if (sub == 3 && (PHM & 32)) {
                pg8::SchedC S{(const char*)X, Wl + WL_C, G, c};
                pg8::EpiC E{ss + (size_t)(2 * l) * M * 16, a.b_gate + l * 3 * DM, (u32x4*)(a.ws + WS_GS) + (size_t)c * 8192, (f32x4*)(a.ws + WS_MACC) + (size_t)c * 16384, (bf16_t*)(a.ws + WS_MB)};
                pg8::gemm_phase(lds, XW, KC, S, E, tid);
            } else if (sub == 4 && (PHM & 64)) {
                pg8::SchedPlain S{(const char*)(a.ws + WS_MB), Wl + WL_OUT, DM, DM, DM / 64, M / 256, DM / 256, G, c, pg8::K_RES};
                pg8::EpiRes E{l == 0 ? a.x : a.out, a.out, X, ss + (size_t)(2 * l + 1) * M * 16};
                pg8::gemm_phase(lds, DM, DM, S, E, tid);
            } else if (sub == 5 && (PHM & 128)) {
                pg8::SchedPlain S{(const char*)X, Wl + WL_GU, XW, DM, DM / 64, M / 256, NGU / 256, G, c, pg8::K_GU};
                pg8::EpiGU E{ss + (size_t)(2 * l + 1) * M * 16, (bf16_t*)(a.ws + WS_FF)};
                pg8::gemm_phase(lds, XW, DM, S, E, tid);
            } else if (sub == 6 && (PHM & 256)) {
                pg8::SchedPlain S{(const char*)(a.ws + WS_FF), Wl + WL_D, DFF, DFF, DFF / 64, M / 256, DM / 256, G, c, pg8::K_RES};
                pg8::EpiRes E{a.out, a.out, X, ss + (size_t)(2 * l + 2) * M * 16};
                pg8::gemm_phase(lds, DFF, DFF, S, E, tid);
            }
        }
        }
        if (ph + 1 < a.ph_hi) xcd_barrier(bar);
    }
}

#ifndef MK_SINGLE
#define MK_SINGLE 0
#endif
extern "C" void kernel_launch(void* const* d_in, const int* in_sizes, int n_in, void* d_out, int out_size, void* d_ws, size_t ws_size, hipStream_t stream) {
    static int grid = 0;
    if (grid == 0) {
        if (n_in != 13 || out_size != M * DM || ws_size < WS_END) { fprintf(stderr, "kernel_launch: unexpected shapes (n_in %d, out %d, ws %zu)\n", n_in, out_size, ws_size); grid = -1; return; }
        int dev = 0, cus = 0, per_cu = 0;
        if (hipGetDevice(&dev) != hipSuccess || hipDeviceGetAttribute(&cus, hipDeviceAttributeMultiprocessorCount, dev) != hipSuccess) { grid = -1; return; }
        if (hipFuncSetAttribute((const void*)mk_fwd, hipFuncAttributeMaxDynamicSharedMemorySize, LDS_BYTES) != hipSuccess) { fprintf(stderr, "kernel_launch: hipFuncSetAttribute failed\n"); grid = -1; return; }
        if (hipOccupancyMaxActiveBlocksPerMultiprocessor(&per_cu, (const void*)mk_fwd, 512, LDS_BYTES) != hipSuccess || per_cu < 1) { fprintf(stderr, "kernel_launch: occupancy query says %d\n", per_cu); per_cu = 1; }
        (void)hipGetLastError();
        grid = cus;
        if (grid > 256) grid = 256;
    }
    if (grid < 0) return;
    (void)hipMemsetAsync((char*)d_ws + WS_CTL, 0, CTL_ZERO_BYTES, stream);
    Args a{};
    a.x = (const float*)d_in[0]; a.norm_mix = (const float*)d_in[1]; a.w_in = (const float*)d_in[2]; a.sinks = (const float*)d_in[3]; a.conv_w = (const float*)d_in[4];
    a.w_branch = (const float*)d_in[5]; a.b_gate = (const float*)d_in[6]; a.w_out = (const float*)d_in[7]; a.norm_ffn = (const float*)d_in[8];
    a.w_g = (const float*)d_in[9]; a.w_u = (const float*)d_in[10]; a.w_d = (const float*)d_in[11]; a.norm_final = (const float*)d_in[12];
    a.out = (float*)d_out; a.ws = (unsigned char*)d_ws;
#if MK_SINGLE
    a.ph_lo = 0; a.ph_hi = NPH;
    hipLaunchKernelGGL(mk_fwd, dim3(grid), dim3(512), LDS_BYTES, stream, a);
#else
    for (int ph = 0; ph < NPH; ++ph) { a.ph_lo = ph; a.ph_hi = ph + 1; hipLaunchKernelGGL(mk_fwd, dim3(grid), dim3(512), LDS_BYTES, stream, a); }
#endif
}
```

Measured before the change: 3.440 ms.

## Fuse branch GEMMs into one K-concatenated pass and keep residual in bf16

The three branch projections are merged into a single K=1536 GEMM against pre-scaled stacked branch weights. A mid-loop hook rescales the accumulator by gate ratios at each branch boundary, which removes the fp32 macc round-trips. The residual stream is carried in the bf16 X buffer instead of fp32 out between layers, and weight conversion is vectorised. Accumulator zeroing moves into the epilogues, retention and attention loads are hoisted or batched, and retention units are reordered. Keeping the residual in bf16 and dividing by gates loses precision, and the gate division can blow up when a gate is near zero.

```diff
diff --git a/kernel.hip b/kernel.hip
--- a/kernel.hip
+++ b/kernel.hip
@@ -24,17 +24,17 @@
 
 constexpr size_t MiB = 1u << 20;
 constexpr size_t WS_CTL = 0, CTL_ZERO_BYTES = 65536;
-constexpr size_t WS_SS = 376 * MiB;
+constexpr size_t WS_SS = 388 * MiB;
 constexpr size_t WS_TABA = 2 * MiB;
 constexpr size_t WS_TABR = 2 * MiB + 131072;
 constexpr size_t WS_W = 4 * MiB;
-constexpr size_t WL_IN = 0, WL_C = 7864320, WL_OUT = 17301504, WL_GU = 19398656, WL_D = 30932992, WL_SIZE = 36700160;
-constexpr size_t WS_X = 144 * MiB;
-constexpr size_t WS_P = 224 * MiB;
+constexpr size_t WL_IN = 0, WL_C = 7864320, WL_B = 17301504, WL_OUT = 20447232, WL_GU = 22544384, WL_D = 34078720, WL_SIZE = 39845888;
+constexpr size_t WS_X = 156 * MiB;
+constexpr size_t WS_P = 236 * MiB;
 constexpr size_t WS_MACC = WS_P, WS_MB = WS_P + 64 * MiB, WS_FF = WS_P;
-constexpr size_t WS_GS = 328 * MiB;
-constexpr size_t WS_KV = 360 * MiB;
-constexpr size_t WS_END = 386 * MiB;
+constexpr size_t WS_GS = 340 * MiB;
+constexpr size_t WS_KV = 372 * MiB;
+constexpr size_t WS_END = 398 * MiB;
 static_assert(WS_W + DEPTH * WL_SIZE <= WS_X, "weights");
 static_assert((size_t)M * XW * 2 <= 80 * MiB && (size_t)M * PW * 2 <= 104 * MiB && (size_t)M * DFF * 2 <= 104 * MiB, "buffers");
 
@@ -53,6 +53,9 @@
     float* out; unsigned char* ws; int ph_lo, ph_hi;
 };
 #define MK_SINGLE 1
+#ifndef DBL_EPI
+#define DBL_EPI 0
+#endif
 namespace pg8 {
 constexpr int BM = 256, BK = 64, HALF = 128, HTB = HALF * BK * 2  , STAGE_BYTES = 8 * HTB, NXCD = 8, WGM = 8;
 
@@ -116,6 +119,7 @@
         const int nt = cur.nt;
         for (int t = 0; t < nt; t += 2) {
             const bool last = (t == nt - 2);
+            if constexpr (Epi::HAS_HOOK) E.hook(acc, cur, t, wid);
             const char* a1 = cA + (size_t)(t + 1) * kstep;
             const char* a2 = last ? nA : cA + (size_t)(t + 2) * kstep; const char* b2 = last ? nB : cB + (size_t)(t + 2) * kstep;
             const char* a3 = a2 + kstep; const char* b3 = b2 + kstep;
@@ -129,16 +133,11 @@
             PG8_WAIT_V(8); PG8_WAIT_L(0); PG8_BAR; PG8_MMA(1, 0, At, B0); PG8_MMA(1, 1, At, B1); PG8_BAR; PG8_SCHED;
         }
         if (wr == 0) PG8_BAR;
-        E(acc, cur, wr, wc, fr, fq, tid);
+#if DBL_EPI
+        if (E.dbl(cur)) { E(acc, cur, wid, false); asm volatile("" ::: "memory"); }
+#endif
+        E(acc, cur, wid, true);
         if (!has_next) break;
-#pragma unroll
-        for (int a = 0; a < 2; ++a)
-#pragma unroll
-            for (int b = 0; b < 2; ++b)
-#pragma unroll
-                for (int m = 0; m < 4; ++m)
-#pragma unroll
-                    for (int n = 0; n < 2; ++n) acc[a][b][m][n] = (f32x4){0.f, 0.f, 0.f, 0.f};
         cur = nxt; cA = nA; cB = nB; ++ui;
         if (wr == 1) PG8_BAR;
     }
@@ -165,14 +164,25 @@
     const float s = ((a[0] + a[1]) + (a[2] + a[3])) + ((b[0] + b[1]) + (b[2] + b[3])) + (((c[0] + c[1]) + (c[2] + c[3])) + ((d[0] + d[1]) + (d[2] + d[3])));
     return rsqrtf(s * (1.f / DM) + EPS);
 }
+#ifndef USE_NT
+#define USE_NT 0
+#endif
+#if USE_NT
+#define NT_STORE(p, v) __builtin_nontemporal_store((v), (p))
+#else
+#define NT_STORE(p, v) (*(p) = (v))
+#endif
+#define EPI_LANE() const int lane_ = (int)__builtin_amdgcn_mbcnt_hi(~0u, __builtin_amdgcn_mbcnt_lo(~0u, 0u)); const int wr = wid >> 2, wc = wid & 3, fr = lane_ & 15, fq = lane_ >> 4, tid = wid * 64 + lane_; (void)wr; (void)wc; (void)fr; (void)fq; (void)tid
 enum { K_IN = 0, K_GATE = 1, K_BRANCH = 2, K_RES = 3, K_GU = 4 };
 
 __device__ __forceinline__ f32x4 rot4(f32x4 v, f32x4 t) { return (f32x4){v[0] * t[0] - v[1] * t[1], v[1] * t[0] + v[0] * t[1], v[2] * t[2] - v[3] * t[3], v[3] * t[2] + v[2] * t[3]}; }
 
 struct EpiIn {
+    static constexpr bool HAS_HOOK = false;
+    __device__ __forceinline__ bool dbl(const Unit&) const { return (DBL_EPI & 1) != 0; }
     bf16_t* P; const float* ss; const f32x4* tabA; const f32x4* tabR;
-    __device__ __forceinline__ void operator()(const f32x4 (&acc)[2][2][4][2], const Unit& u, int wr, int wc, int fr, int fq, int tid) const {
-        asm volatile("" : "+v"(fr), "+v"(fq));
+    __device__ __forceinline__ void operator()(f32x4 (&acc)[2][2][4][2], const Unit& u, int wid, const bool zacc) const {
+        EPI_LANE();
         const int pn = u.pn;
         const int cw = wc * 32 + 8 * fq;
         const int p0 = (wc & 1) * 32 + 8 * fq;
@@ -189,7 +199,7 @@
                     const int gc = pn * 256 + bj * 128 + cw;
                     if (pn >= 11) {
                         u32x2 w; w.x = pk2(v0[0] * v0[1], v0[2] * v0[3]); w.y = pk2(v1[0] * v1[1], v1[2] * v1[3]);
-                        *(u32x2*)(P + (size_t)row * PW + 2816 + ((gc - 2816) >> 1)) = w;
+                        NT_STORE((u32x2*)(P + (size_t)row * PW + 2816 + ((gc - 2816) >> 1)), w);
                     } else {
                         if (pn < 2 || (pn == 2 && bj == 0)) {
                             if (p0 < 16) {
@@ -206,20 +216,47 @@
                             for (int j = 0; j < 4; ++j) { v0[j] = fsilu(v0[j]); v1[j] = fsilu(v1[j]); }
                         }
                         u32x4 w; w.x = pk2(v0[0], v0[1]); w.y = pk2(v0[2], v0[3]); w.z = pk2(v1[0], v1[1]); w.w = pk2(v1[2], v1[3]);
-                        *(u32x4*)(P + (size_t)row * PW + gc) = w;
+                        NT_STORE((u32x4*)(P + (size_t)row * PW + gc), w);
                     }
+                    if (zacc) { acc[ai][bj][m][0] = (f32x4){0.f, 0.f, 0.f, 0.f}; acc[ai][bj][m][1] = (f32x4){0.f, 0.f, 0.f, 0.f}; }
                 }
             }
     }
 };
 
 struct EpiC {
-    const float* ss; const float* bg; u32x4* Gs; f32x4* macc; bf16_t* mb;
-    __device__ __forceinline__ void operator()(const f32x4 (&acc)[2][2][4][2], const Unit& u, int wr, int wc, int fr, int fq, int tid) const {
-        asm volatile("" : "+v"(fr), "+v"(fq), "+v"(tid));
+    static constexpr bool HAS_HOOK = true;
+    __device__ __forceinline__ bool dbl(const Unit&) const { return false; }
+    const float* ss; const float* bg; u32x4* G0; u32x4* G12; bf16_t* mb;
+    __device__ __forceinline__ u32x4* gbuf(int br) const { return br == 0 ? G0 : G12 + (size_t)(br - 1) * 8192; }
+    __device__ __forceinline__ void hook(f32x4 (&acc)[2][2][4][2], const Unit& u, int t, int wid) const {
+        if (u.kind != K_BRANCH || (t != 8 && t != 16)) return;
+        EPI_LANE();
+        const int br = (t >> 3) - 1;
+        const u32x4* Ga = gbuf(br); const u32x4* Gb = gbuf(br + 1);
+#pragma unroll
+        for (int ai = 0; ai < 2; ++ai)
+#pragma unroll
+            for (int m = 0; m < 4; ++m) {
+#pragma unroll
+                for (int bj = 0; bj < 2; ++bj) {
+                    const int idx = (ai * 4 + m) * 2 + bj;
+                    const u32x4 ga = Ga[(unsigned)(idx * 512 + tid)], gb = Gb[(unsigned)(idx * 512 + tid)];
+                    f32x4 d0 = (f32x4){bflo(gb.x), bfhi(gb.x), bflo(gb.y), bfhi(gb.y)}, d1 = (f32x4){bflo(gb.z), bfhi(gb.z), bflo(gb.w), bfhi(gb.w)};
+#pragma unroll
+                    for (int j = 0; j < 4; ++j) { d0[j] = __builtin_amdgcn_rcpf(fmaxf(d0[j], 1e-30f)); d1[j] = __builtin_amdgcn_rcpf(fmaxf(d1[j], 1e-30f)); }
+                    acc[ai][bj][m][0] = acc[ai][bj][m][0] * ((f32x4){bflo(ga.x), bfhi(ga.x), bflo(ga.y), bfhi(ga.y)} * d0);
+                    acc[ai][bj][m][1] = acc[ai][bj][m][1] * ((f32x4){bflo(ga.z), bfhi(ga.z), bflo(ga.w), bfhi(ga.w)} * d1);
+                }
+                asm volatile("" ::: "memory");
+            }
+    }
+    __device__ __forceinline__ void operator()(f32x4 (&acc)[2][2][4][2], const Unit& u, int wid, const bool zacc) const {
+        EPI_LANE();
         const int cw = u.pn * 256 + wc * 32 + 8 * fq;
         if (EPIC_TEST(u.kind == K_GATE)) {
-            const float* b = bg + u.aux * DM + cw;
+            const int br = u.aux;
+            const float* b = bg + br * DM + cw; u32x4* Gw = gbuf(br);
 #pragma unroll
             for (int ai = 0; ai < 2; ++ai)
 #pragma unroll
@@ -232,12 +269,13 @@
 #pragma unroll
                         for (int j = 0; j < 4; ++j) { v0[j] = fsigm(v0[j]); v1[j] = fsigm(v1[j]); }
                         u32x4 w; w.x = pk2(v0[0], v0[1]); w.y = pk2(v0[2], v0[3]); w.z = pk2(v1[0], v1[1]); w.w = pk2(v1[2], v1[3]);
-                        Gs[((ai * 4 + m) * 2 + bj) * 512 + tid] = w;
+                        Gw[(unsigned)(((ai * 4 + m) * 2 + bj) * 512 + tid)] = w;
+                        if (zacc) { acc[ai][bj][m][0] = (f32x4){0.f, 0.f, 0.f, 0.f}; acc[ai][bj][m][1] = (f32x4){0.f, 0.f, 0.f, 0.f}; }
                     }
                     asm volatile("" ::: "memory");
                 }
         } else {
-            const int br = u.aux;
+            const u32x4* Ga = gbuf(2);
 #pragma unroll
             for (int ai = 0; ai < 2; ++ai)
 #pragma unroll
@@ -246,13 +284,12 @@
 #pragma unroll
                     for (int bj = 0; bj < 2; ++bj) {
                         const int idx = (ai * 4 + m) * 2 + bj;
-                        const u32x4 g = Gs[idx * 512 + tid];
-                        f32x4 v0 = acc[ai][bj][m][0] * (f32x4){bflo(g.x), bfhi(g.x), bflo(g.y), bfhi(g.y)};
-                        f32x4 v1 = acc[ai][bj][m][1] * (f32x4){bflo(g.z), bfhi(g.z), bflo(g.w), bfhi(g.w)};
-                        if (br > 0) { v0 = v0 + macc[(idx * 2) * 512 + tid]; v1 = v1 + macc[(idx * 2 + 1) * 512 + tid]; }
-                        if (br < 2) { macc[(idx * 2) * 512 + tid] = v0; macc[(idx * 2 + 1) * 512 + tid] = v1; }
-                        else { u32x4 w; w.x = pk2(v0[0], v0[1]); w.y = pk2(v0[2], v0[3]); w.z = pk2(v1[0], v1[1]); w.w = pk2(v1[2], v1[3]);
-                               *(u32x4*)(mb + (size_t)row * DM + bj * 128 + cw) = w; }
+                        const u32x4 g = Ga[(unsigned)(idx * 512 + tid)];
+                        const f32x4 v0 = acc[ai][bj][m][0] * (f32x4){bflo(g.x), bfhi(g.x), bflo(g.y), bfhi(g.y)};
+                        const f32x4 v1 = acc[ai][bj][m][1] * (f32x4){bflo(g.z), bfhi(g.z), bflo(g.w), bfhi(g.w)};
+                        u32x4 w; w.x = pk2(v0[0], v0[1]); w.y = pk2(v0[2], v0[3]); w.z = pk2(v1[0], v1[1]); w.w = pk2(v1[2], v1[3]);
+                        *(u32x4*)(mb + (size_t)row * DM + bj * 128 + cw) = w;
+                        if (zacc) { acc[ai][bj][m][0] = (f32x4){0.f, 0.f, 0.f, 0.f}; acc[ai][bj][m][1] = (f32x4){0.f, 0.f, 0.f, 0.f}; }
                     }
                     asm volatile("" ::: "memory");
                 }
@@ -261,9 +298,11 @@
 };
 
 struct EpiRes {
-    const float* rin; float* H; bf16_t* hb; float* ssout;
-    __device__ __forceinline__ void operator()(const f32x4 (&acc)[2][2][4][2], const Unit& u, int wr, int wc, int fr, int fq, int tid) const {
-        asm volatile("" : "+v"(fr), "+v"(fq));
+    static constexpr bool HAS_HOOK = false;
+    __device__ __forceinline__ bool dbl(const Unit&) const { return (DBL_EPI & 4) != 0 && rin != H; }
+    const float* rin; float* H; bf16_t* hb; float* ssout; int mode;
+    __device__ __forceinline__ void operator()(f32x4 (&acc)[2][2][4][2], const Unit& u, int wid, const bool zacc) const {
+        EPI_LANE();
         const int cw = u.pn * 256 + wc * 32 + 8 * fq;
 #pragma unroll
         for (int ai = 0; ai < 2; ++ai)
@@ -274,11 +313,16 @@
 #pragma unroll
                 for (int bj = 0; bj < 2; ++bj) {
                     const size_t o = (size_t)row * DM + bj * 128 + cw;
-                    const f32x4 v0 = acc[ai][bj][m][0] + *(const f32x4*)(rin + o), v1 = acc[ai][bj][m][1] + *(const f32x4*)(rin + o + 4);
-                    *(f32x4*)(H + o) = v0; *(f32x4*)(H + o + 4) = v1;
+                    bf16_t* hp = hb + (size_t)row * XW + bj * 128 + cw;
+                    f32x4 r0, r1;
+                    if (mode & 1) { const u32x4 w = *(const u32x4*)hp; r0 = (f32x4){bflo(w.x), bfhi(w.x), bflo(w.y), bfhi(w.y)}; r1 = (f32x4){bflo(w.z), bfhi(w.z), bflo(w.w), bfhi(w.w)}; }
+                    else { r0 = *(const f32x4*)(rin + o); r1 = *(const f32x4*)(rin + o + 4); }
+                    const f32x4 v0 = acc[ai][bj][m][0] + r0, v1 = acc[ai][bj][m][1] + r1;
+                    if (mode & 2) { *(f32x4*)(H + o) = v0; *(f32x4*)(H + o + 4) = v1; }
                     u32x4 w; w.x = pk2(v0[0], v0[1]); w.y = pk2(v0[2], v0[3]); w.z = pk2(v1[0], v1[1]); w.w = pk2(v1[2], v1[3]);
-                    *(u32x4*)(hb + (size_t)row * XW + bj * 128 + cw) = w;
+                    *(u32x4*)hp = w;
                     s += (v0[0] * v0[0] + v0[1] * v0[1]) + (v0[2] * v0[2] + v0[3] * v0[3]) + (v1[0] * v1[0] + v1[1] * v1[1]) + (v1[2] * v1[2] + v1[3] * v1[3]);
+                    if (zacc) { acc[ai][bj][m][0] = (f32x4){0.f, 0.f, 0.f, 0.f}; acc[ai][bj][m][1] = (f32x4){0.f, 0.f, 0.f, 0.f}; }
                 }
                 s += __shfl_xor(s, 16); s += __shfl_xor(s, 32);
                 if (fq == 0) ssout[(size_t)row * 16 + u.pn * 4 + wc] = s;
@@ -287,9 +331,11 @@
 };
 
 struct EpiGU {
+    static constexpr bool HAS_HOOK = false;
+    __device__ __forceinline__ bool dbl(const Unit&) const { return (DBL_EPI & 2) != 0; }
     const float* ss; bf16_t* ff;
-    __device__ __forceinline__ void operator()(const f32x4 (&acc)[2][2][4][2], const Unit& u, int wr, int wc, int fr, int fq, int tid) const {
-        asm volatile("" : "+v"(fr), "+v"(fq));
+    __device__ __forceinline__ void operator()(f32x4 (&acc)[2][2][4][2], const Unit& u, int wid, const bool zacc) const {
+        EPI_LANE();
         const int cj = u.pn * 128 + wc * 16 + 4 * fq;
 #pragma unroll
         for (int ai = 0; ai < 2; ++ai)
@@ -301,7 +347,8 @@
                 for (int bj = 0; bj < 2; ++bj) {
                     const f32x4 v0 = acc[ai][bj][m][0] * rstd, v1 = acc[ai][bj][m][1] * rstd;
                     u32x2 w; w.x = pk2(fsilu(v0[0]) * v0[1], fsilu(v0[2]) * v0[3]); w.y = pk2(fsilu(v1[0]) * v1[1], fsilu(v1[2]) * v1[3]);
-                    *(u32x2*)(ff + (size_t)row * DFF + bj * 64 + cj) = w;
+                    NT_STORE((u32x2*)(ff + (size_t)row * DFF + bj * 64 + cj), w);
+                    if (zacc) { acc[ai][bj][m][0] = (f32x4){0.f, 0.f, 0.f, 0.f}; acc[ai][bj][m][1] = (f32x4){0.f, 0.f, 0.f, 0.f}; }
                 }
             }
     }
@@ -316,14 +363,14 @@
     }
 };
 struct SchedC {
-    const char* X; const char* Wc; int G, c;
+    const char* X; const char* Wg; const char* Wb; int G, c;
     __device__ __forceinline__ bool next(int i, Unit& u) const {
-        const int j = i / 6, sub = i - 6 * j, L = j * G + c; if (L >= 64 * 4) return false;
+        const int j = i >> 2, sub = i & 3, L = j * G + c; if (L >= 64 * 4) return false;
         tile_of(L, 64, 4, u.pm, u.pn);
-        const int br = sub >> 1; const bool gate = !(sub & 1);
-        u.A = X + (size_t)u.pm * 256 * XW * 2 + (gate ? 0 : (1024 + 512 * br) * 2);
-        u.B = Wc + (size_t)br * (1024 * KC * 2) + (size_t)u.pn * 256 * KC * 2 + (gate ? 0 : 1024 * 2);
-        u.nt = gate ? 16 : 8; u.kind = gate ? K_GATE : K_BRANCH; u.aux = br; return true;
+        const bool gate = sub < 3;
+        u.A = X + (size_t)u.pm * 256 * XW * 2 + (gate ? 0 : 1024 * 2);
+        u.B = gate ? Wg + (size_t)sub * (1024 * KC * 2) + (size_t)u.pn * 256 * KC * 2 : Wb + (size_t)u.pn * 256 * KC * 2;
+        u.nt = gate ? 16 : 24; u.kind = gate ? K_GATE : K_BRANCH; u.aux = sub; return true;
     }
 };
 }
@@ -341,45 +388,49 @@
 }
 #define LDS_WAIT() asm volatile("s_waitcnt lgkmcnt(0)" ::: "memory")
 
-__device__ __forceinline__ int src_in(int n) {
-    if (n < 640) { const int p = n & 63; return (p < 16) ? (n & ~63) + ((p & 1) ? 8 + (p >> 1) : (p >> 1)) : n; }
-    if (n < 768) return n;
-    if (n < 1280) { const int p = n & 63; return (n & ~63) + ((p & 1) ? 32 + (p >> 1) : (p >> 1)); }
-    if (n < 2816) return n;
-    const int j = (n - 2816) >> 1; return (n & 1) ? 3328 + j : 2816 + j;
-}
-__device__ __forceinline__ void cvt_item(const float* wcol, size_t ldw, const float* scale, bf16_t* dst, int ld, int k0, LAS float* scr, int lane) {
-#pragma unroll 8
-    for (int i = 0; i < 32; ++i) { const int kk = 2 * i + (lane >> 5); float v = wcol[(size_t)(k0 + kk) * ldw]; if (scale) v *= scale[k0 + kk]; scr[kk * 33 + (lane & 31)] = v; }
+__device__ __forceinline__ int dst_in(int s) {
+    if (s < 640) { const int p = s & 63; return (p < 16) ? (s & ~63) + ((p < 8) ? 2 * p : 2 * (p - 8) + 1) : s; }
+    if (s < 768) return s;
+    if (s < 1280) { const int p = s & 63; return (s & ~63) + ((p < 32) ? 2 * p : 2 * (p - 32) + 1); }
+    if (s < 2816) return s;
+    return (s < 3328) ? 2816 + 2 * (s - 2816) : 2816 + 2 * (s - 3328) + 1;
+}
+__device__ __forceinline__ void cvt_item(const float* W, size_t ldw, int c0, const float* scale, bf16_t* dst, int ld, int k0, int mode, int rmul, int radd, LAS float* scr, int lane) {
+    const int kr = lane >> 3, c4 = lane & 7;
+    f32x4 v[8];
+#pragma unroll
+    for (int i = 0; i < 8; ++i) v[i] = *(const f32x4*)(W + (size_t)(k0 + 8 * i + kr) * ldw + c0 + 4 * c4);
+#pragma unroll
+    for (int i = 0; i < 8; ++i) { const float sc = scale ? scale[k0 + 8 * i + kr] : 1.f; LAS float* d = scr + (8 * i + kr) * 33 + 4 * c4; d[0] = v[i][0] * sc; d[1] = v[i][1] * sc; d[2] = v[i][2] * sc; d[3] = v[i][3] * sc; }
     LDS_WAIT(); asm volatile("" ::: "memory");
     const int c = lane & 7;
 #pragma unroll
     for (int j = 0; j < 4; ++j) { const int n = (lane >> 3) + 8 * j; const LAS float* s = scr + (8 * c) * 33 + n;
         u32x4 o; o.x = pk2(s[0 * 33], s[1 * 33]); o.y = pk2(s[2 * 33], s[3 * 33]); o.z = pk2(s[4 * 33], s[5 * 33]); o.w = pk2(s[6 * 33], s[7 * 33]);
-        *(u32x4*)(dst + (size_t)n * ld + k0 + 8 * c) = o; }
+        const int row = (mode ? dst_in(c0 + n) : c0 + n) * rmul + radd;
+        *(u32x4*)(dst + (size_t)row * ld + k0 + 8 * c) = o; }
     LDS_WAIT(); asm volatile("" ::: "memory");
 }
-constexpr int CV_J0 = 1920, CV_J1 = 1536, CV_J2 = 768, CV_J3 = 512, CV_J4 = 2816, CV_J5 = 1408, CV_PER_LAYER = CV_J0 + CV_J1 + CV_J2 + CV_J3 + CV_J4 + CV_J5;
+constexpr int CV_J0 = 3456, CV_J2 = 768, CV_J3 = 512, CV_J4 = 2816, CV_J5 = 1408, CV_PER_LAYER = CV_J0 + CV_J2 + CV_J3 + CV_J4 + CV_J5;
 __device__ __forceinline__ void phase_prologue(const Args& a, LAS unsigned char* lds, int G, const int tid) {
     const int lane = tid & 63, wave = tid >> 6;
     const int gw = blockIdx.x * 8 + wave, NGW = G * 8;
     LAS float* scr = (LAS float*)(lds + wave * 16384);
-    const int ln = lane & 31;
     for (int it = gw; it < DEPTH * CV_PER_LAYER; it += NGW) {
         const int l = it / CV_PER_LAYER; int r = it - l * CV_PER_LAYER;
         bf16_t* Wl = (bf16_t*)(a.ws + WS_W + (size_t)l * WL_SIZE);
-        if (r < CV_J0) { const int kb = r / 120, nb = r % 120, n = nb * 32 + ln;
-            cvt_item(a.w_in + (size_t)l * DM * DIN + src_in(n), DIN, a.norm_mix + l * DM, Wl + WL_IN / 2 + (size_t)nb * 32 * DM, DM, kb * 64, scr, lane); continue; } r -= CV_J0;
-        if (r < CV_J1) { const int kb = r / 96, nb = r % 96, n = nb * 32 + ln;
-            cvt_item(a.w_in + (size_t)l * DM * DIN + 3840 + n, DIN, a.norm_mix + l * DM, Wl + WL_C / 2 + (size_t)nb * 32 * KC, KC, kb * 64, scr, lane); continue; } r -= CV_J1;
-        if (r < CV_J2) { const int kb = r / 96, nb = r % 96, n = nb * 32 + ln, i = n >> 10;
-            cvt_item(a.w_branch + ((size_t)(l * 3 + i) * 512) * DM + (n & 1023), DM, nullptr, Wl + WL_C / 2 + (size_t)nb * 32 * KC + 1024, KC, kb * 64, scr, lane); continue; } r -= CV_J2;
-        if (r < CV_J3) { const int kb = r / 32, nb = r % 32, n = nb * 32 + ln;
-            cvt_item(a.w_out + (size_t)l * DM * DM + n, DM, nullptr, Wl + WL_OUT / 2 + (size_t)nb * 32 * DM, DM, kb * 64, scr, lane); continue; } r -= CV_J3;
-        if (r < CV_J4) { const int kb = r / 176, nb = r % 176, n = nb * 32 + ln;
-            cvt_item(((n & 1) ? a.w_u : a.w_g) + (size_t)l * DM * DFF + (n >> 1), DFF, a.norm_ffn + l * DM, Wl + WL_GU / 2 + (size_t)nb * 32 * DM, DM, kb * 64, scr, lane); continue; } r -= CV_J4;
-        { const int kb = r / 32, nb = r % 32, n = nb * 32 + ln;
-            cvt_item(a.w_d + (size_t)l * DFF * DM + n, DM, nullptr, Wl + WL_D / 2 + (size_t)nb * 32 * DFF, DFF, kb * 64, scr, lane); }
+        if (r < CV_J0) { const int kb = r / 216, cb = r % 216;
+            if (cb < 120) cvt_item(a.w_in + (size_t)l * DM * DIN, DIN, cb * 32, a.norm_mix + l * DM, Wl + WL_IN / 2, DM, kb * 64, 1, 1, 0, scr, lane);
+            else          cvt_item(a.w_in + (size_t)l * DM * DIN, DIN, cb * 32, a.norm_mix + l * DM, Wl + WL_C / 2, KC, kb * 64, 0, 1, -3840, scr, lane);
+            continue; } r -= CV_J0;
+        if (r < CV_J2) { const int i = r >> 8, kb = (r >> 5) & 7, cb = r & 31;
+            cvt_item(a.w_branch + (size_t)(l * 3 + i) * 512 * DM, DM, cb * 32, nullptr, Wl + WL_B / 2 + i * 512, KC, kb * 64, 0, 1, 0, scr, lane); continue; } r -= CV_J2;
+        if (r < CV_J3) { const int kb = r >> 5, cb = r & 31;
+            cvt_item(a.w_out + (size_t)l * DM * DM, DM, cb * 32, nullptr, Wl + WL_OUT / 2, DM, kb * 64, 0, 1, 0, scr, lane); continue; } r -= CV_J3;
+        if (r < CV_J4) { const int up = r / 1408, q = r % 1408, kb = q / 88, cb = q % 88;
+            cvt_item((up ? a.w_u : a.w_g) + (size_t)l * DM * DFF, DFF, cb * 32, a.norm_ffn + l * DM, Wl + WL_GU / 2, DM, kb * 64, 0, 2, up, scr, lane); continue; } r -= CV_J4;
+        { const int kb = r >> 5, cb = r & 31;
+            cvt_item(a.w_d + (size_t)l * DFF * DM, DM, cb * 32, nullptr, Wl + WL_D / 2, DFF, kb * 64, 0, 1, 0, scr, lane); }
     }
     bf16_t* X = (bf16_t*)(a.ws + WS_X); float* ss = (float*)(a.ws + WS_SS);
     for (int row = gw; row < M; row += NGW) {
@@ -569,16 +620,17 @@
     LAS bf16_t* Ks = (LAS bf16_t*)lds;
     LAS bf16_t* Vt = Ks + 256 * 72;
     const long row0 = (long)b * SEQ + n * 128 - 128;
-    for (int c = tid; c < 2048; c += 512) {
-        const int key = c >> 3, ch = c & 7; u32x4 kv = {0u, 0u, 0u, 0u};
-        if (n > 0 || key >= 128) kv = *(const u32x4*)(P + (size_t)(row0 + key) * PW + 512 + g * 64 + ch * 8);
-        *(LAS u32x4*)(Ks + key * 72 + ch * 8) = kv;
-    }
-    for (int it = tid; it < 1024; it += 512) {
-        const int kp = it & 127, ch = it >> 7; u32x4 w0 = {0u, 0u, 0u, 0u}, w1 = {0u, 0u, 0u, 0u};
-        if (n > 0 || kp >= 64) { const bf16_t* src = P + (size_t)(row0 + 2 * kp) * PW + 640 + g * 64 + ch * 8; w0 = *(const u32x4*)src; w1 = *(const u32x4*)(src + PW); }
-        tr_store8((LAS unsigned*)Vt, 130, ch * 8, kp, w0, w1);
-    }
+    { u32x4 kv[4], w0[2], w1[2];
+#pragma unroll
+      for (int i = 0; i < 4; ++i) { const int c = tid + 512 * i, key = c >> 3, ch = c & 7; kv[i] = (u32x4){0u, 0u, 0u, 0u};
+          if (n > 0 || key >= 128) kv[i] = *(const u32x4*)(P + (size_t)(row0 + key) * PW + 512 + g * 64 + ch * 8); }
+#pragma unroll
+      for (int i = 0; i < 2; ++i) { const int it = tid + 512 * i, kp = it & 127, ch = it >> 7; w0[i] = (u32x4){0u, 0u, 0u, 0u}; w1[i] = w0[i];
+          if (n > 0 || kp >= 64) { const bf16_t* src = P + (size_t)(row0 + 2 * kp) * PW + 640 + g * 64 + ch * 8; w0[i] = *(const u32x4*)src; w1[i] = *(const u32x4*)(src + PW); } }
+#pragma unroll
+      for (int i = 0; i < 4; ++i) { const int c = tid + 512 * i, key = c >> 3, ch = c & 7; *(LAS u32x4*)(Ks + key * 72 + ch * 8) = kv[i]; }
+#pragma unroll
+      for (int i = 0; i < 2; ++i) { const int it = tid + 512 * i, kp = it & 127, ch = it >> 7; tr_store8((LAS unsigned*)Vt, 130, ch * 8, kp, w0[i], w1[i]); } }
     __syncthreads();
     const int hq = g * 4 + (wid >> 1);
     const float sink2 = sinks[hq] * LOG2E;
@@ -682,12 +734,36 @@
     LAS bf16_t* Vt = Ks + 128 * 72;
     LAS float* ssq = (LAS float*)(Vt + 128 * 136);
     const size_t rowc = (size_t)b * SEQ + n * 128; const float lg = lg_gamma(h);
+    const int rb = wid >> 1, eh = wid & 1;
+    const size_t qrow = rowc + 32 * rb + r32;
+    bf16x8 qf[4]; u32x2 gw[2][4];
+    { const bf16_t* qp = P + qrow * PW + 768 + h * 64 + 8 * hh;
+#pragma unroll
+      for (int s = 0; s < 4; ++s) qf[s] = *(const bf16x8*)(qp + 16 * s);
+      const bf16_t* gp = P + qrow * PW + 1792 + h * 128 + 64 * eh + 4 * hh;
+#pragma unroll
+      for (int et = 0; et < 2; ++et)
+#pragma unroll
+          for (int g4 = 0; g4 < 4; ++g4) gw[et][g4] = *(const u32x2*)(gp + 32 * et + 8 * g4); }
     { const int e = tid >> 2, d0 = (tid & 3) * 16; f32x4 s[4];
 #pragma unroll
       for (int k = 0; k < 4; ++k) s[k] = (f32x4){0.f, 0.f, 0.f, 0.f};
-      for (int j = 0; j < n; ++j) { const float w = ex2((float)((n - 1 - j) * 128) * lg); const f32x4* kj = (const f32x4*)(kvT + ((size_t)(unit - n + j) * 128 + e) * 64 + d0);
-#pragma unroll
-          for (int k = 0; k < 4; ++k) s[k] = s[k] + kj[k] * w; }
+      const f32x4* kb = (const f32x4*)(kvT + ((size_t)(unit - n) * 128 + e) * 64 + d0);
+      int j = 0;
+      for (; j + 4 <= n; j += 4) {
+          f32x4 t[4][4];
+#pragma unroll
+          for (int q = 0; q < 4; ++q)
+#pragma unroll
+              for (int k = 0; k < 4; ++k) t[q][k] = kb[(size_t)(j + q) * 2048 + k];
+#pragma unroll
+          for (int q = 0; q < 4; ++q) { const float w = ex2((float)((n - 1 - j - q) * 128) * lg);
+#pragma unroll
+              for (int k = 0; k < 4; ++k) s[k] = s[k] + t[q][k] * w; }
+      }
+      for (; j < n; ++j) { const float w = ex2((float)((n - 1 - j) * 128) * lg);
+#pragma unroll
+          for (int k = 0; k < 4; ++k) s[k] = s[k] + kb[(size_t)j * 2048 + k] * w; }
       u32x4 w0, w1; w0.x = pk2(s[0][0], s[0][1]); w0.y = pk2(s[0][2], s[0][3]); w0.z = pk2(s[1][0], s[1][1]); w0.w = pk2(s[1][2], s[1][3]);
       w1.x = pk2(s[2][0], s[2][1]); w1.y = pk2(s[2][2], s[2][3]); w1.z = pk2(s[3][0], s[3][1]); w1.w = pk2(s[3][2], s[3][3]);
       *(LAS u32x4*)(St + e * 72 + d0) = w0; *(LAS u32x4*)(St + e * 72 + d0 + 8) = w1; }
@@ -697,12 +773,6 @@
         tr_store8((LAS unsigned*)Vt, 68, ch * 8, tp, *(const u32x4*)src, *(const u32x4*)(src + PW));
     }
     __syncthreads();
-    const int rb = wid >> 1, eh = wid & 1;
-    const size_t qrow = rowc + 32 * rb + r32;
-    bf16x8 qf[4];
-    { const bf16_t* qp = P + qrow * PW + 768 + h * 64 + 8 * hh;
-#pragma unroll
-      for (int s = 0; s < 4; ++s) qf[s] = *(const bf16x8*)(qp + 16 * s); }
     f32x16 o[2];
 #pragma unroll
     for (int i = 0; i < 16; ++i) { o[0][i] = 0.f; o[1][i] = 0.f; }
@@ -739,13 +809,12 @@
     if (hh == 0) ssq[eh * 128 + 32 * rb + r32] = sq;
     __syncthreads();
     const float rs = rsqrtf((ssq[32 * rb + r32] + ssq[128 + 32 * rb + r32]) * (1.f / 128.f) + EPS);
-    const bf16_t* gp = P + qrow * PW + 1792 + h * 128 + 64 * eh + 4 * hh;
     bf16_t* op = X + qrow * XW + 1536 + h * 128 + 64 * eh + 4 * hh;
 #pragma unroll
     for (int et = 0; et < 2; ++et)
 #pragma unroll
-        for (int g4 = 0; g4 < 4; ++g4) { const u32x2 gw = *(const u32x2*)(gp + 32 * et + 8 * g4); u32x2 w;
-            w.x = pk2(o[et][4 * g4] * rs * bflo(gw.x), o[et][4 * g4 + 1] * rs * bfhi(gw.x)); w.y = pk2(o[et][4 * g4 + 2] * rs * bflo(gw.y), o[et][4 * g4 + 3] * rs * bfhi(gw.y));
+        for (int g4 = 0; g4 < 4; ++g4) { const u32x2 g = gw[et][g4]; u32x2 w;
+            w.x = pk2(o[et][4 * g4] * rs * bflo(g.x), o[et][4 * g4 + 1] * rs * bfhi(g.x)); w.y = pk2(o[et][4 * g4 + 2] * rs * bflo(g.y), o[et][4 * g4 + 3] * rs * bfhi(g.y));
             *(u32x2*)(op + 32 * et + 8 * g4) = w; }
     __syncthreads();
 }
@@ -817,6 +886,12 @@
 #ifndef MIX_NAIVE
 #define MIX_NAIVE 0
 #endif
+#ifndef RES_BF16
+#define RES_BF16 1
+#endif
+#ifndef DBL_BAR
+#define DBL_BAR 0
+#endif
 #ifndef DBLM
 #define DBLM 0
 #endif
@@ -864,15 +939,15 @@
 #if MIX_NAIVE & 2
                 for (int u = c; u < 512; u += G) ret_naive(lds, P, kvb, X, u, tid);
 #else
-                for (int u = c; u < 512; u += G) ret_mfma(lds, P, kvb, X, u, tid);
+                for (int u = c; u < 512; u += G) ret_mfma(lds, P, kvb, X, (u < 256) ? u : (u & ~15) | (15 - (u & 15)), tid);
 #endif
             } else if (sub == 3 && (PHM & 32)) {
-                pg8::SchedC S{(const char*)X, Wl + WL_C, G, c};
-                pg8::EpiC E{ss + (size_t)(2 * l) * M * 16, a.b_gate + l * 3 * DM, (u32x4*)(a.ws + WS_GS) + (size_t)c * 8192, (f32x4*)(a.ws + WS_MACC) + (size_t)c * 16384, (bf16_t*)(a.ws + WS_MB)};
+                pg8::SchedC S{(const char*)X, Wl + WL_C, Wl + WL_B, G, c};
+                pg8::EpiC E{ss + (size_t)(2 * l) * M * 16, a.b_gate + l * 3 * DM, (u32x4*)(a.ws + WS_GS) + (size_t)c * 8192, (u32x4*)(a.ws + WS_MACC) + (size_t)c * 16384, (bf16_t*)(a.ws + WS_MB)};
                 pg8::gemm_phase(lds, XW, KC, S, E, tid);
             } else if (sub == 4 && (PHM & 64)) {
                 pg8::SchedPlain S{(const char*)(a.ws + WS_MB), Wl + WL_OUT, DM, DM, DM / 64, M / 256, DM / 256, G, c, pg8::K_RES};
-                pg8::EpiRes E{l == 0 ? a.x : a.out, a.out, X, ss + (size_t)(2 * l + 1) * M * 16};
+                pg8::EpiRes E{l == 0 ? a.x : a.out, a.out, X, ss + (size_t)(2 * l + 1) * M * 16, RES_BF16 ? (l == 0 ? 0 : 1) : 2};
                 pg8::gemm_phase(lds, DM, DM, S, E, tid);
             } else if (sub == 5 && (PHM & 128)) {
                 pg8::SchedPlain S{(const char*)X, Wl + WL_GU, XW, DM, DM / 64, M / 256, NGU / 256, G, c, pg8::K_GU};
@@ -880,12 +955,16 @@
                 pg8::gemm_phase(lds, XW, DM, S, E, tid);
             } else if (sub == 6 && (PHM & 256)) {
                 pg8::SchedPlain S{(const char*)(a.ws + WS_FF), Wl + WL_D, DFF, DFF, DFF / 64, M / 256, DM / 256, G, c, pg8::K_RES};
-                pg8::EpiRes E{a.out, a.out, X, ss + (size_t)(2 * l + 2) * M * 16};
+                pg8::EpiRes E{a.out, a.out, X, ss + (size_t)(2 * l + 2) * M * 16, RES_BF16 ? (l == DEPTH - 1 ? 3 : 1) : 2};
                 pg8::gemm_phase(lds, DFF, DFF, S, E, tid);
             }
         }
         }
-        if (ph + 1 < a.ph_hi) xcd_barrier(bar);
+        if (ph + 1 < a.ph_hi) { xcd_barrier(bar);
+#if DBL_BAR
+            xcd_barrier(bar);
+#endif
+        }
     }
 }
 
```

After: 3.067 ms. -10.8%, faster.
